# Optimization experiments

Hardware: AMD Instinct MI355X
Metric: run time of the kernel (lower is better)

The kernel has to match this reference:

```python
"""Bidirectional hybrid encoder trunk: DEPTH pre-RMSNorm residual layers, each a single parallel-branch mixer sub-layer.
Per layer: h = RMSNorm(x); one combined input projection h @ w_in is partitioned into
  A: dilated sliding-window attention (3 head groups with (window, dilation) = (128,1), (512,4), (2048,16), 8 heads x 128 each,
     64 strided keys per side + self, outputs of the groups combined per position/head by their softmax denominators)
  B: Hyena order-2 operator (3 width-3 centred-conv projections v, x1, x2; two implicit long filters per channel and direction,
     FFT convolution, forward + backward direction summed)
  C: differential attention (8 heads, two softmax maps per head, learned lambda, per-head RMSNorm), dense over all keys in 128-query blocks
  plus a SiLU gate path per branch and three per-channel sigmoid merge gates.
Each branch output * SiLU(gate path) is projected to D_MODEL, merged by its sigmoid gate, summed, then one output projection.
A T5 bucketed relative-position bias table (shared by all layers) is added to the logits of mixers A and C.
Input x: (BATCH, SEQ, D_MODEL) float32. Output: (BATCH, SEQ, D_MODEL).
"""
import math
import jax, jax.numpy as jnp
from jax import lax
import numpy as np

D_MODEL = 2048
BATCH = 1
SEQ = 8192
DEPTH = 4

BRANCH_WIDTH = 1024
N_BRANCH = 3
DIL_PAIRS = ((128, 1), (512, 4), (2048, 16))
N_DIL_GROUPS = 3
A_HEADS = 8
A_HEAD_DIM = 128
HY_BANDS = 16
HY_EMB_DIM = 1 + 2 * HY_BANDS
HY_FFN = 64
HY_ORDER = 2
HY_SHORT = 3
HY_TARGET = 1e-2
HY_FAST_PCT = 0.3
HY_SLOW_PCT = 1.5
C_HEADS = 8
C_QK_DIM = 64
C_V_DIM = 128
Q_BLOCK = 128
N_BUCKETS = 32
REL_MAX_DIST = 1024
N_BIAS_HEADS = N_DIL_GROUPS * A_HEADS + C_HEADS
NORM_EPS = 1e-6
NEG = -1e30

A_QKV_COLS = N_DIL_GROUPS * 3 * A_HEADS * A_HEAD_DIM
B_IN_COLS = (HY_ORDER + 1) * BRANCH_WIDTH
C_QKV_COLS = 2 * 2 * C_HEADS * C_QK_DIM + C_HEADS * C_V_DIM
MERGE_COLS = N_BRANCH * D_MODEL
COL_SIZES = (A_QKV_COLS, BRANCH_WIDTH, B_IN_COLS, BRANCH_WIDTH, C_QKV_COLS, BRANCH_WIDTH, MERGE_COLS)
IN_COLS = int(sum(COL_SIZES))
SPLITS = [int(s) for s in np.cumsum(COL_SIZES)[:-1]]


def rms_norm(x, g):
    xf = x.astype(jnp.float32)
    y = xf * lax.rsqrt(jnp.mean(xf * xf, axis=-1, keepdims=True) + NORM_EPS)
    return (y * g.astype(jnp.float32)).astype(x.dtype)


def t5_bucket(rel):
    """T5 bidirectional bucket of rel = key_pos - query_pos (int32)."""
    nb = N_BUCKETS // 2
    max_exact = nb // 2
    ret = (rel > 0).astype(jnp.int32) * nb
    n = jnp.abs(rel)
    nf = jnp.maximum(n, 1).astype(jnp.float32)
    large = max_exact + (jnp.log(nf / max_exact) / math.log(REL_MAX_DIST / max_exact) * (nb - max_exact)).astype(jnp.int32)
    large = jnp.minimum(large, nb - 1)
    return ret + jnp.where(n < max_exact, n, large)


def dilated_group(q, k, v, bias_tab, dil, reach):
    """q,k,v: (B,S,H,hd). Each query attends to positions i + dil*j, |j| <= reach.
    Keys are gathered by stride (residue classes mod dil), then banded blocks of size reach.
    Returns output (B,S,H,hd) and log-denominator (B,S,H)."""
    B, S, H, hd = q.shape
    n = S // dil
    blk = reach
    nb = -(-n // blk)
    n_pad = nb * blk

    def split_res(t):
        return t.reshape(B, n, dil, H, hd).transpose(0, 2, 3, 1, 4)

    qs, ks, vs = split_res(q), split_res(k), split_res(v)
    qb = jnp.pad(qs, ((0, 0), (0, 0), (0, 0), (0, n_pad - n), (0, 0))).reshape(B, dil, H, nb, blk, hd)

    def band(t):
        tp = jnp.pad(t, ((0, 0), (0, 0), (0, 0), (blk, n_pad - n + blk), (0, 0)))
        tb = tp.reshape(B, dil, H, nb + 2, blk, hd)
        return jnp.concatenate([tb[:, :, :, :-2], tb[:, :, :, 1:-1], tb[:, :, :, 2:]], axis=4)

    kb, vb = band(ks), band(vs)
    t_idx = jnp.arange(blk)[:, None]
    u_idx = jnp.arange(3 * blk)[None, :]
    rel = u_idx - blk - t_idx
    m_k = jnp.arange(nb)[:, None, None] * blk - blk + u_idx
    valid = (jnp.abs(rel) <= reach)[None] & (m_k >= 0) & (m_k < n)
    bias = bias_tab[t5_bucket(rel * dil)].astype(jnp.float32).transpose(2, 0, 1)
    scale = 1.0 / math.sqrt(hd)
    logits = jnp.einsum('bdhnqc,bdhnkc->bdhnqk', qb, kb, preferred_element_type=jnp.float32) * scale
    logits = jnp.where(valid[None, None, None], logits + bias[None, None, :, None], NEG)
    lse = jax.nn.logsumexp(logits, axis=-1)
    p = jnp.exp(logits - lse[..., None])
    o = jnp.einsum('bdhnqk,bdhnkc->bdhnqc', p.astype(v.dtype), vb)
    o = o.reshape(B, dil, H, n_pad, hd)[:, :, :, :n].transpose(0, 3, 1, 2, 4).reshape(B, S, H, hd)
    lse = lse.reshape(B, dil, H, n_pad)[..., :n].transpose(0, 3, 1, 2).reshape(B, S, H)
    return o, lse


def diff_attention(q, k, v, lam, bias_tab):
    """q,k: (B,S,H,2,dq); v: (B,S,H,dv); lam scalar; bias_tab (N_BUCKETS,H). Dense bidirectional, 128-query blocks."""
    B, S, H, _, dq = q.shape
    nqb = S // Q_BLOCK
    qb = q.reshape(B, nqb, Q_BLOCK, H, 2, dq).transpose(1, 0, 2, 3, 4, 5)
    kpos = jnp.arange(S)
    scale = 1.0 / math.sqrt(dq)

    def one_block(args):
        qblk, bi = args
        qpos = bi * Q_BLOCK + jnp.arange(Q_BLOCK)
        bias = bias_tab[t5_bucket(kpos[None, :] - qpos[:, None])].astype(jnp.float32).transpose(2, 0, 1)
        logits = jnp.einsum('bqhcd,bkhcd->bhcqk', qblk, k, preferred_element_type=jnp.float32) * scale
        p = jax.nn.softmax(logits + bias[None, :, None], axis=-1)
        a = p[:, :, 0] - lam * p[:, :, 1]
        return jnp.einsum('bhqk,bkhd->bqhd', a.astype(v.dtype), v)

    o = lax.map(one_block, (qb, jnp.arange(nqb)))
    return o.transpose(1, 0, 2, 3, 4).reshape(B, S, H, v.shape[-1])


def short_conv(u, w):
    """Centred depthwise conv of width HY_SHORT. u: (B,S,C), w: (HY_SHORT,C)."""
    C = u.shape[-1]
    pad = HY_SHORT // 2
    return lax.conv_general_dilated(u, w[:, None, :].astype(u.dtype), window_strides=(1,), padding=((pad, pad),),
                                    dimension_numbers=('NWC', 'WIO', 'NWC'), feature_group_count=C)


def hyena_filters(L, w1, b1, freq, w2, b2, w3):
    """Implicit filters for positions 0..L-1: (L, HY_ORDER, 2 directions, BRANCH_WIDTH) float32."""
    f32 = jnp.float32
    t = jnp.linspace(0.0, 1.0, L, dtype=f32)[:, None]
    w = 2.0 * math.pi * jnp.arange(L, dtype=f32)[:, None] / L
    fb = jnp.linspace(1e-4, HY_BANDS - 1, HY_BANDS, dtype=f32)[None]
    z = jnp.concatenate([t, jnp.cos(fb * w), -jnp.sin(fb * w)], axis=-1)
    freq = freq.astype(f32)
    hid = jnp.sin(freq[0] * (z @ w1.astype(f32) + b1.astype(f32)))
    hid = jnp.sin(freq[1] * (hid @ w2.astype(f32) + b2.astype(f32)))
    h = (hid @ w3.astype(f32)).reshape(L, HY_ORDER, 2, BRANCH_WIDTH)
    max_decay = math.log(HY_TARGET) / HY_FAST_PCT
    min_decay = math.log(HY_TARGET) / HY_SLOW_PCT
    deltas = jnp.linspace(min_decay, max_decay, BRANCH_WIDTH, dtype=f32)
    decay = jnp.exp(-t * jnp.abs(deltas)[None])
    return h * decay[:, None, None, :]


def fft_conv(z, h):
    """One-sided long convolution y[t] = sum_{s<=t} h[t-s] z[s]. z: (B,L,C) f32, h: (L,C) f32."""
    L = z.shape[1]
    n = 2 * L
    Z = jnp.fft.rfft(z, n=n, axis=1)
    Hf = jnp.fft.rfft(h, n=n, axis=0)
    return jnp.fft.irfft(Z * Hf[None], n=n, axis=1)[:, :L]


def bidir_long_conv(z, h_fwd, h_bwd, skip):
    zf = z.astype(jnp.float32)
    y = fft_conv(zf, h_fwd) + jnp.flip(fft_conv(jnp.flip(zf, 1), h_bwd), 1) + skip.astype(jnp.float32) * zf
    return y.astype(z.dtype)


def setup_inputs(seed: int = 0) -> dict:
    key = jax.random.key(seed)
    ks = jax.random.split(key, 20)
    f32 = jnp.float32
    nrm = lambda k, shape, s: jax.random.normal(k, shape, f32) * s
    return {
        "x": nrm(ks[0], (BATCH, SEQ, D_MODEL), 1.0),
        "norm_g": 1.0 + nrm(ks[1], (DEPTH, D_MODEL), 0.02),
        "final_g": 1.0 + nrm(ks[2], (D_MODEL,), 0.02),
        "w_in": nrm(ks[3], (DEPTH, D_MODEL, IN_COLS), D_MODEL ** -0.5),
        "merge_b": nrm(ks[4], (DEPTH, N_BRANCH, D_MODEL), 0.02),
        "rel_bias": nrm(ks[5], (N_BUCKETS, N_BIAS_HEADS), 0.2),
        "hy_conv": nrm(ks[6], (DEPTH, HY_SHORT, B_IN_COLS), HY_SHORT ** -0.5),
        "hy_w1": nrm(ks[7], (DEPTH, HY_EMB_DIM, HY_FFN), HY_EMB_DIM ** -0.5),
        "hy_b1": nrm(ks[8], (DEPTH, HY_FFN), 0.1),
        "hy_freq": 1.0 + nrm(ks[9], (DEPTH, 2, HY_FFN), 0.05),
        "hy_w2": nrm(ks[10], (DEPTH, HY_FFN, HY_FFN), HY_FFN ** -0.5),
        "hy_b2": nrm(ks[11], (DEPTH, HY_FFN), 0.1),
        "hy_w3": nrm(ks[12], (DEPTH, HY_FFN, HY_ORDER * 2 * BRANCH_WIDTH), 0.05 * HY_FFN ** -0.5),
        "hy_skip": nrm(ks[13], (DEPTH, HY_ORDER, BRANCH_WIDTH), 0.5),
        "diff_lam": nrm(ks[14], (DEPTH, 4, C_QK_DIM), 0.1),
        "diff_g": 1.0 + nrm(ks[15], (DEPTH, C_V_DIM), 0.02),
        "w_proj": nrm(ks[16], (DEPTH, N_BRANCH, BRANCH_WIDTH, D_MODEL), BRANCH_WIDTH ** -0.5),
        "w_out": nrm(ks[17], (DEPTH, D_MODEL, D_MODEL), D_MODEL ** -0.5),
    }


def reference(x, norm_g, final_g, w_in, merge_b, rel_bias, hy_conv, hy_w1, hy_b1, hy_freq, hy_w2, hy_b2, hy_w3,
              hy_skip, diff_lam, diff_g, w_proj, w_out):
    B, S, _ = x.shape
    W = BRANCH_WIDTH
    for l in range(DEPTH):
        h = rms_norm(x, norm_g[l])
        proj = h @ w_in[l]
        a_qkv, a_gate, b_in, b_gate, c_qkv, c_gate, merge = jnp.split(proj, SPLITS, axis=-1)

        a_qkv = a_qkv.reshape(B, S, N_DIL_GROUPS, 3, A_HEADS, A_HEAD_DIM)
        outs, lses = [], []
        for g, (win, dil) in enumerate(DIL_PAIRS):
            o_g, lse_g = dilated_group(a_qkv[:, :, g, 0], a_qkv[:, :, g, 1], a_qkv[:, :, g, 2],
                                       rel_bias[:, g * A_HEADS:(g + 1) * A_HEADS], dil, win // (2 * dil))
            outs.append(o_g)
            lses.append(lse_g)
        wts = jax.nn.softmax(jnp.stack(lses), axis=0)
        a_out = jnp.einsum('gbsh,gbshd->bshd', wts, jnp.stack(outs).astype(jnp.float32)).astype(x.dtype)
        a_out = a_out.reshape(B, S, W) * jax.nn.silu(a_gate)

        u = short_conv(b_in, hy_conv[l])
        v, x1, x2 = jnp.split(u, 3, axis=-1)
        filt = hyena_filters(S, hy_w1[l], hy_b1[l], hy_freq[l], hy_w2[l], hy_b2[l], hy_w3[l])
        z = v
        for o, gate in enumerate((x1, x2)):
            z = gate * bidir_long_conv(z, filt[:, o, 0], filt[:, o, 1], hy_skip[l, o])
        b_out = z * jax.nn.silu(b_gate)

        qk_w = 2 * C_HEADS * C_QK_DIM
        cq = c_qkv[..., :qk_w].reshape(B, S, C_HEADS, 2, C_QK_DIM)
        ck = c_qkv[..., qk_w:2 * qk_w].reshape(B, S, C_HEADS, 2, C_QK_DIM)
        cv = c_qkv[..., 2 * qk_w:].reshape(B, S, C_HEADS, C_V_DIM)
        lam_init = 0.8 - 0.6 * math.exp(-0.3 * l)
        dl = diff_lam[l].astype(jnp.float32)
        lam = jnp.exp(jnp.sum(dl[0] * dl[1])) - jnp.exp(jnp.sum(dl[2] * dl[3])) + lam_init
        c_o = diff_attention(cq, ck, cv, lam, rel_bias[:, N_DIL_GROUPS * A_HEADS:])
        c_o = rms_norm(c_o, diff_g[l]) * (1.0 - lam_init)
        c_out = c_o.reshape(B, S, W) * jax.nn.silu(c_gate)

        branches = jnp.stack([a_out, b_out, c_out], axis=2)
        proj_b = jnp.einsum('bsnw,nwd->bsnd', branches, w_proj[l])
        gates = jax.nn.sigmoid(merge.reshape(B, S, N_BRANCH, D_MODEL) + merge_b[l])
        y = jnp.sum(gates * proj_b, axis=2)
        x = x + y @ w_out[l]
    return rms_norm(x, final_g)
```

## Files before the change

### kernel.hip

```cpp
#include <hip/hip_runtime.h>
#include <hip/hip_cooperative_groups.h>
#include <cstdio>
namespace cg = cooperative_groups;
#define DI __device__ __forceinline__
#define LAS __attribute__((address_space(3)))
typedef unsigned short bf16_t;
typedef short bf16x8 __attribute__((ext_vector_type(8)));
typedef short s16x4 __attribute__((ext_vector_type(4)));
typedef float f32x4 __attribute__((ext_vector_type(4)));
typedef float f32x16 __attribute__((ext_vector_type(16)));
typedef float f32x2 __attribute__((ext_vector_type(2)));
typedef float cf __attribute__((ext_vector_type(2)));
typedef __bf16 bf16x2n __attribute__((ext_vector_type(2)));
typedef unsigned u32x2 __attribute__((ext_vector_type(2)));
typedef unsigned u32x4 __attribute__((ext_vector_type(4)));

DI unsigned pk2(float lo, float hi) { f32x2 v = {lo, hi}; return __builtin_bit_cast(unsigned, __builtin_convertvector(v, bf16x2n)); }
DI float bflo(unsigned u) { return __uint_as_float(u << 16); }
DI float bfhi(unsigned u) { return __uint_as_float(u & 0xffff0000u); }
DI float silu_f(float x) { return x / (1.0f + __expf(-x)); }
DI float sigm_f(float x) { return 1.0f / (1.0f + __expf(-x)); }

DI int tidx() { int t = threadIdx.x; asm volatile("" : "+v"(t)); return t; }

constexpr int S = 8192, D = 2048, NIN = 24576, DEPTH = 4;
constexpr int C_AGATE = 9216, C_BIN = 10240, C_BGATE = 13312, C_CQKV = 14336, C_CGATE = 17408, C_MERGE = 18432;
constexpr float LOG2E = 1.4426950408889634f;
constexpr int NTHR = 512, NWAVES = 8;
constexpr int LDS_MAIN = 143360, LDS_AUX = 16384, LDS_BYTES = LDS_MAIN + LDS_AUX;

constexpr size_t WS_WIN  = 0;
constexpr size_t WS_WPR  = WS_WIN  + (size_t)DEPTH * NIN * D * 2;
constexpr size_t WS_WOUT = WS_WPR  + (size_t)DEPTH * 3 * D * 1024 * 2;
constexpr size_t WS_SPEC = WS_WOUT + (size_t)DEPTH * D * D * 2;
constexpr size_t WS_HID2 = WS_SPEC + (size_t)DEPTH * 2 * 512 * 8208 * 16;
constexpr size_t WS_BIAS = WS_HID2 + (size_t)DEPTH * S * 64 * 4;
constexpr size_t WS_X    = WS_BIAS + 524288;
constexpr size_t WS_H    = WS_X    + (size_t)S * D * 4;
constexpr size_t WS_PROJ = WS_H    + (size_t)S * D * 2;
constexpr size_t WS_BINT = WS_PROJ + (size_t)S * NIN * 2;
constexpr size_t WS_VTA  = WS_BINT + (size_t)3072 * S * 4;
constexpr size_t WS_VTC  = WS_VTA  + (size_t)3 * 1024 * S * 2;
constexpr size_t WS_OA   = WS_VTC  + (size_t)1024 * S * 2;
constexpr size_t WS_LSEA = WS_OA   + (size_t)3 * S * 1024 * 4;
constexpr size_t WS_Z2T  = WS_LSEA + (size_t)3 * S * 8 * 4;
constexpr size_t WS_BR   = WS_Z2T  + (size_t)1024 * S * 4;
constexpr size_t WS_YF   = WS_BR   + (size_t)3 * S * 1024 * 2;
constexpr size_t WS_YB   = WS_YF   + (size_t)S * D * 4;
constexpr size_t WS_CTMP = WS_YB   + (size_t)S * D * 2;
constexpr size_t WS_BAR  = WS_CTMP + (size_t)S * 1024 * 4;
constexpr size_t WS_END  = WS_BAR + 16384;

struct Params {
    const float* in[18];
    float* out;
    unsigned char* ws;
    int ph_lo, ph_hi;
};
enum { I_X = 0, I_NORMG, I_FINALG, I_WIN, I_MERGEB, I_RELB, I_HYCONV, I_HYW1, I_HYB1, I_HYFREQ, I_HYW2, I_HYB2, I_HYW3, I_HYSKIP, I_DLAM, I_DG, I_WPROJ, I_WOUT };

namespace pg8 {
constexpr int BM = 256, BK = 64, HALF = 128, HTB = HALF * BK * 2, NXCD = 8, WGM = 8;
DI int lds_byte(int r, int c) { const int st = (r >> 4) * 2 + (c >> 5), rr = r & 15, cc = c & 31, ob = rr * 64 + cc * 2; return st * 1024 + (ob ^ (((ob >> 9) & 1) << 5)); }
DI void stage_rc(int b, int& R, int& C) { const int st = b / 1024, sb = b % 1024, swz = sb ^ (((sb >> 9) & 1) << 5); R = (st >> 1) * 16 + swz / 64; C = (st & 1) * 32 + (swz % 64) / 2; }
struct Unit { int pm, pn; };
struct Gemm { const bf16_t* A; const bf16_t* Bt; int M, N, K; };
struct StaticOrder {
    int nM, nN, nwg, G, c;
    DI void init(int M, int N, int G_, int c_) { nM = M / BM; nN = N / BM; nwg = nM * nN; G = G_; c = c_; }
    DI bool next(int i, Unit& u) const {
        const long L = (long)i * G + c; if (L >= nwg) return false;
        int wgid = (int)L; { const int q = nwg / NXCD, r = nwg % NXCD, xcd = wgid % NXCD, off = wgid / NXCD; wgid = (xcd < r ? xcd * (q + 1) : r * (q + 1) + (xcd - r) * q) + off; }
        const int nig = WGM * nN, gid = wgid / nig, fm = gid * WGM, gsz = (nM - fm) < WGM ? (nM - fm) : WGM;
        u.pm = fm + ((wgid % nig) % gsz); u.pn = (wgid % nig) / gsz; return true;
    }
};
template <class Epi, class Sched>
DI void gemm_phase(LAS unsigned char* lds, const Gemm g, const Sched& S, const Epi& E) {
    const int tid = tidx(), wid = __builtin_amdgcn_readfirstlane(tid >> 6), lane = tid & 63, wr = wid >> 2, wc = wid & 3, fr = lane & 15, fq = lane >> 4;
    const int K = g.K, nt = K / BK;
    unsigned voffA[2], voffB[2];
#pragma unroll
    for (int i = 0; i < 2; ++i) { int R, C; stage_rc(tid * 16 + i * 8192, R, C); voffA[i] = (unsigned)(R * K + C) * 2u; voffB[i] = (unsigned)(R * K + C) * 2u; }
    const size_t kstep = (size_t)(BK * 2);
    const size_t hstep = (size_t)HALF * K * 2;
    const size_t tstep = 2 * hstep;
    const unsigned ldsw = (unsigned)wid * 1024u;
    const int aoff = lds_byte(wr * 64 + fr, fq * 8), boff = lds_byte(wc * 32 + fr, fq * 8);
#define PG8_SA(b, h) (((b) * 2 + (h)) * HTB)
#define PG8_SB(b, h) ((4 + (b) * 2 + (h)) * HTB)
#define PG8_STAGE(bufoff, gbase, voff) do { _Pragma("unroll") for (int _i = 0; _i < 2; ++_i) \
        __builtin_amdgcn_global_load_lds((const unsigned*)((const char*)(gbase) + (voff)[_i]), (LAS unsigned*)(lds + (bufoff) + ldsw + _i * 8192), 16, 0, 0); } while (0)
#define PG8_LDA(dst, b, h) do { _Pragma("unroll") for (int m = 0; m < 4; ++m) _Pragma("unroll") for (int k = 0; k < 2; ++k) dst[m][k] = *(const LAS bf16x8*)(lds + PG8_SA(b, h) + aoff + m * 2048 + k * 1024); } while (0)
#define PG8_LDB(dst, b, h) do { _Pragma("unroll") for (int n = 0; n < 2; ++n) _Pragma("unroll") for (int k = 0; k < 2; ++k) dst[n][k] = *(const LAS bf16x8*)(lds + PG8_SB(b, h) + boff + n * 2048 + k * 1024); } while (0)
#define PG8_MMA(ai, bj, At, Bt) do { __builtin_amdgcn_s_setprio(1); _Pragma("unroll") for (int m = 0; m < 4; ++m) _Pragma("unroll") for (int n = 0; n < 2; ++n) _Pragma("unroll") for (int k = 0; k < 2; ++k) \
        acc[ai][bj][m][n] = __builtin_amdgcn_mfma_f32_16x16x32_bf16(Bt[n][k], At[m][k], acc[ai][bj][m][n], 0, 0, 0); __builtin_amdgcn_s_setprio(0); } while (0)
#define PG8_WAIT_V(n) asm volatile("s_waitcnt vmcnt(" #n ")" ::: "memory")
#define PG8_WAIT_L(n) asm volatile("s_waitcnt lgkmcnt(" #n ")" ::: "memory")
#define PG8_BAR __builtin_amdgcn_s_barrier()
#define PG8_SCHED __builtin_amdgcn_sched_barrier(0)
    Unit cur, nxt; int ui = 0;
    if (!S.next(0, cur)) return;
    f32x4 acc[2][2][4][2];
#pragma unroll
    for (int a = 0; a < 2; ++a)
#pragma unroll
        for (int b = 0; b < 2; ++b)
#pragma unroll
            for (int m = 0; m < 4; ++m)
#pragma unroll
                for (int n = 0; n < 2; ++n) acc[a][b][m][n] = (f32x4){0.f, 0.f, 0.f, 0.f};
    bf16x8 At[4][2], B0[2][2], B1[2][2];
    const char* cA = (const char*)g.A + (size_t)cur.pm * tstep; const char* cB = (const char*)g.Bt + (size_t)cur.pn * tstep;
    PG8_STAGE(PG8_SB(0, 0), cB, voffB); PG8_STAGE(PG8_SA(0, 0), cA, voffA); PG8_STAGE(PG8_SB(0, 1), cB + hstep, voffB); PG8_STAGE(PG8_SA(0, 1), cA + hstep, voffA);
    if (wr == 1) PG8_BAR;
    PG8_WAIT_V(4); PG8_BAR;
    PG8_STAGE(PG8_SB(1, 0), cB + kstep, voffB); PG8_STAGE(PG8_SA(1, 0), cA + kstep, voffA); PG8_STAGE(PG8_SB(1, 1), cB + hstep + kstep, voffB);
    PG8_WAIT_V(6); PG8_BAR;
    for (;;) {
        const bool has_next = S.next(ui + 1, nxt);
        const char* nA = has_next ? (const char*)g.A + (size_t)nxt.pm * tstep : cA; const char* nB = has_next ? (const char*)g.Bt + (size_t)nxt.pn * tstep : cB;
        for (int t = 0; t < nt; t += 2) {
            const bool last = (t == nt - 2);
            const char* a1 = cA + (size_t)(t + 1) * kstep;
            const char* a2 = last ? nA : cA + (size_t)(t + 2) * kstep; const char* b2 = last ? nB : cB + (size_t)(t + 2) * kstep;
            const char* a3 = a2 + kstep; const char* b3 = b2 + kstep;
            PG8_LDB(B0, 0, 0); PG8_SCHED; PG8_LDA(At, 0, 0); PG8_STAGE(PG8_SA(1, 1), a1 + hstep, voffA);
            PG8_WAIT_L(8); PG8_BAR; PG8_WAIT_L(0); PG8_MMA(0, 0, At, B0); PG8_BAR; PG8_SCHED;
            PG8_LDB(B1, 0, 1); PG8_STAGE(PG8_SB(0, 0), b2, voffB);
            PG8_BAR; PG8_WAIT_L(0); PG8_MMA(0, 1, At, B1); PG8_BAR;
            PG8_LDA(At, 0, 1); PG8_STAGE(PG8_SA(0, 0), a2, voffA);
            PG8_BAR; PG8_WAIT_L(0); PG8_MMA(1, 0, At, B0); PG8_BAR; PG8_SCHED;
            PG8_STAGE(PG8_SB(0, 1), b2 + hstep, voffB);
            PG8_WAIT_V(6); PG8_BAR; PG8_MMA(1, 1, At, B1); PG8_BAR;
            PG8_LDB(B0, 1, 0); PG8_SCHED; PG8_LDA(At, 1, 0); PG8_STAGE(PG8_SA(0, 1), a2 + hstep, voffA);
            PG8_WAIT_L(8); PG8_BAR; PG8_WAIT_L(0); PG8_MMA(0, 0, At, B0); PG8_BAR; PG8_SCHED;
            PG8_LDB(B1, 1, 1); PG8_STAGE(PG8_SB(1, 0), b3, voffB);
            PG8_BAR; PG8_WAIT_L(0); PG8_MMA(0, 1, At, B1); PG8_BAR;
            PG8_LDA(At, 1, 1); PG8_STAGE(PG8_SA(1, 0), a3, voffA);
            PG8_BAR; PG8_WAIT_L(0); PG8_MMA(1, 0, At, B0); PG8_BAR; PG8_SCHED;
            PG8_STAGE(PG8_SB(1, 1), b3 + hstep, voffB);
            PG8_WAIT_V(6); PG8_BAR; PG8_MMA(1, 1, At, B1); PG8_BAR;
        }
        E(acc, cur, wr, wc, fr, fq);
        if (!has_next) break;
#pragma unroll
        for (int a = 0; a < 2; ++a)
#pragma unroll
            for (int b = 0; b < 2; ++b)
#pragma unroll
                for (int m = 0; m < 4; ++m)
#pragma unroll
                    for (int n = 0; n < 2; ++n) acc[a][b][m][n] = (f32x4){0.f, 0.f, 0.f, 0.f};
        cur = nxt; cA = nA; cB = nB; ++ui;
    }
    PG8_WAIT_V(0);
    if (wr == 0) PG8_BAR;
    PG8_BAR;
#undef PG8_SA
#undef PG8_SB
#undef PG8_STAGE
#undef PG8_LDA
#undef PG8_LDB
#undef PG8_MMA
#undef PG8_WAIT_V
#undef PG8_WAIT_L
#undef PG8_BAR
#undef PG8_SCHED
}
}

struct EpiIn {
    bf16_t* proj; bf16_t* vta; bf16_t* vtc; float* bint;
    DI void operator()(const f32x4 (&acc)[2][2][4][2], const pg8::Unit& u, int wr, int wc, int fr, int fq) const {
        const int colt = u.pn * 256;
        int kind = 0;
        if (colt < C_AGATE) { if ((colt % 3072) >= 2048) kind = 1; }
        else if (colt >= C_BIN && colt < C_BGATE) kind = 2;
        else if (colt >= C_CQKV + 2048 && colt < C_CGATE) kind = 3;
        const int row0 = u.pm * 256 + wr * 64 + fr, col0 = colt + wc * 32 + 4 * fq;
        if (kind == 0) {
#pragma unroll
            for (int ai = 0; ai < 2; ++ai)
#pragma unroll
                for (int m = 0; m < 4; ++m) { bf16_t* rp = proj + (size_t)(row0 + ai * 128 + m * 16) * NIN + col0;
#pragma unroll
                    for (int bj = 0; bj < 2; ++bj)
#pragma unroll
                        for (int n = 0; n < 2; ++n) { const f32x4 a = acc[ai][bj][m][n]; u32x2 o = {pk2(a[0], a[1]), pk2(a[2], a[3])}; *(u32x2*)(rp + bj * 128 + n * 16) = o; } }
        } else if (kind == 2) {
#pragma unroll
            for (int ai = 0; ai < 2; ++ai)
#pragma unroll
                for (int m = 0; m < 4; ++m) { const int row = row0 + ai * 128 + m * 16;
#pragma unroll
                    for (int bj = 0; bj < 2; ++bj)
#pragma unroll
                        for (int n = 0; n < 2; ++n) { const f32x4 a = acc[ai][bj][m][n]; float* bp = bint + (size_t)(col0 + bj * 128 + n * 16 - C_BIN) * S + row;
#pragma unroll
                            for (int e = 0; e < 4; ++e) bp[(size_t)e * S] = a[e]; } }
        } else {
            int sh = 0; bf16_t* base;
            if (kind == 1) { const int g = colt / 3072; sh = 2 * g; base = vta + (ptrdiff_t)(g * 1024 - g * 3072 - 2048) * (ptrdiff_t)S; }
            else base = vtc - (ptrdiff_t)(C_CQKV + 2048) * (ptrdiff_t)S;
#pragma unroll
            for (int ai = 0; ai < 2; ++ai)
#pragma unroll
                for (int m = 0; m < 4; ++m) { const int row = row0 + ai * 128 + m * 16; const int prow = (kind == 3) ? ((row & ~12) | ((row & 4) << 1) | ((row & 8) >> 1)) : (((row & ((1 << sh) - 1)) * (S >> sh)) + (row >> sh));
#pragma unroll
                    for (int bj = 0; bj < 2; ++bj)
#pragma unroll
                        for (int n = 0; n < 2; ++n) { const f32x4 a = acc[ai][bj][m][n]; bf16_t* bp = base + (ptrdiff_t)(col0 + bj * 128 + n * 16) * (ptrdiff_t)S + prow;
                            const unsigned p0 = pk2(a[0], a[1]), p1 = pk2(a[2], a[3]);
                            bp[0] = (bf16_t)(p0 & 0xffff); bp[(size_t)S] = (bf16_t)(p0 >> 16); bp[(size_t)2 * S] = (bf16_t)(p1 & 0xffff); bp[(size_t)3 * S] = (bf16_t)(p1 >> 16); } }
        }
    }
};
struct ProjOrder {
    pg8::StaticOrder so;
    DI bool next(int i, pg8::Unit& u) const { pg8::Unit b; if (!so.next(i / 3, b)) return false; const int nb = i % 3; u.pm = b.pm + 32 * nb; u.pn = b.pn + 8 * nb; return true; }
};
struct EpiProj {
    const bf16_t* proj; const float* mb; float* yf; bf16_t* yb;
    DI void operator()(const f32x4 (&acc)[2][2][4][2], const pg8::Unit& u, int wr, int wc, int fr, int fq) const {
        const int nb = u.pm >> 5;
        const int row0 = (u.pm & 31) * 256 + wr * 64 + fr, col0 = (u.pn & 7) * 256 + wc * 32 + 4 * fq;
#pragma unroll
        for (int ai = 0; ai < 2; ++ai)
#pragma unroll
            for (int m = 0; m < 4; ++m) { const int row = row0 + ai * 128 + m * 16;
#pragma unroll
                for (int bj = 0; bj < 2; ++bj)
#pragma unroll
                    for (int n = 0; n < 2; ++n) { const int col = col0 + bj * 128 + n * 16; const f32x4 a = acc[ai][bj][m][n];
                        const u32x2 mg = *(const u32x2*)(proj + (size_t)row * NIN + C_MERGE + nb * D + col);
                        const f32x4 b4 = *(const f32x4*)(mb + nb * D + col);
                        f32x4 v;
                        v[0] = a[0] * sigm_f(bflo(mg[0]) + b4[0]); v[1] = a[1] * sigm_f(bfhi(mg[0]) + b4[1]);
                        v[2] = a[2] * sigm_f(bflo(mg[1]) + b4[2]); v[3] = a[3] * sigm_f(bfhi(mg[1]) + b4[3]);
                        float* yp = yf + (size_t)row * D + col;
                        if (nb > 0) v += *(const f32x4*)yp;
                        if (nb < 2) *(f32x4*)yp = v;
                        else { u32x2 o = {pk2(v[0], v[1]), pk2(v[2], v[3])}; *(u32x2*)(yb + (size_t)row * D + col) = o; } } }
    }
};
struct EpiOut {
    const float* xold; float* xnew;
    DI void operator()(const f32x4 (&acc)[2][2][4][2], const pg8::Unit& u, int wr, int wc, int fr, int fq) const {
        const int row0 = u.pm * 256 + wr * 64 + fr, col0 = u.pn * 256 + wc * 32 + 4 * fq;
#pragma unroll
        for (int ai = 0; ai < 2; ++ai)
#pragma unroll
            for (int m = 0; m < 4; ++m) { const int row = row0 + ai * 128 + m * 16;
#pragma unroll
                for (int bj = 0; bj < 2; ++bj)
#pragma unroll
                    for (int n = 0; n < 2; ++n) { const size_t o = (size_t)row * D + col0 + bj * 128 + n * 16;
                        *(f32x4*)(xnew + o) = *(const f32x4*)(xold + o) + acc[ai][bj][m][n]; } }
    }
};
DI float wave_sum(float v) {
#pragma unroll
    for (int o = 1; o < 64; o <<= 1) v += __shfl_xor(v, o);
    return v;
}
DI int crow(int reg, int h) { return (reg & 3) + 8 * (reg >> 2) + 4 * h; }
DI bf16x8 pack8(const f32x16& x, const int s) {
    u32x4 p;
    p[0] = pk2(x[8 * s + 0], x[8 * s + 1]); p[1] = pk2(x[8 * s + 2], x[8 * s + 3]);
    p[2] = pk2(x[8 * s + 4], x[8 * s + 5]); p[3] = pk2(x[8 * s + 6], x[8 * s + 7]);
    return __builtin_bit_cast(bf16x8, p);
}
#define MFMA32(a, b, c) __builtin_amdgcn_mfma_f32_32x32x16_bf16((a), (b), (c), 0, 0, 0)

DI void transpose_item(const float* Wsrc, int K, int N, bf16_t* WT, LAS float* scr, int item, int lane) {
    const int nblk = N / 64, kb = item / nblk, nb = item % nblk, k0 = 64 * kb, n0 = 64 * nb;
    const int lr = lane >> 4, lc = (lane & 15) * 4;
    f32x4 v[16];
#pragma unroll
    for (int i = 0; i < 16; ++i) v[i] = *(const f32x4*)(Wsrc + (size_t)(k0 + 4 * i + lr) * N + n0 + lc);
#pragma unroll
    for (int i = 0; i < 16; ++i) { LAS float* d = scr + (4 * i + lr) * 65 + lc; d[0] = v[i][0]; d[1] = v[i][1]; d[2] = v[i][2]; d[3] = v[i][3]; }
    __builtin_amdgcn_wave_barrier();
    const int c = lane & 7;
#pragma unroll
    for (int j = 0; j < 8; ++j) { const int n = (lane >> 3) + 8 * j; const LAS float* s = scr + (8 * c) * 65 + n;
        u32x4 o; o[0] = pk2(s[0 * 65], s[1 * 65]); o[1] = pk2(s[2 * 65], s[3 * 65]); o[2] = pk2(s[4 * 65], s[5 * 65]); o[3] = pk2(s[6 * 65], s[7 * 65]);
        *(u32x4*)(WT + (size_t)(n0 + n) * K + k0 + 8 * c) = o; }
    __builtin_amdgcn_wave_barrier();
}
DI int t5_bucket(int rel) {
    const int ret = rel > 0 ? 16 : 0; const int n = rel < 0 ? -rel : rel;
    const float nf = (float)(n > 1 ? n : 1);
    int large = 8 + (int)(logf(nf / 8.0f) / 4.852030263919617f * 8.0f);
    large = large < 15 ? large : 15;
    return ret + (n < 8 ? n : large);
}
DI void phase_prologue(const Params& p, LAS unsigned char* lds) {
    const int tid = tidx(), wave = tid >> 6, lane = tid & 63;
    const int gw = blockIdx.x * NWAVES + wave, NGW = gridDim.x * NWAVES;
    LAS float* scr = (LAS float*)(lds + wave * 16640);
    bf16_t* win_t = (bf16_t*)(p.ws + WS_WIN); bf16_t* wpr_t = (bf16_t*)(p.ws + WS_WPR); bf16_t* wout_t = (bf16_t*)(p.ws + WS_WOUT);
    constexpr int IT_IN = (D / 64) * (NIN / 64), IT_PR = (1024 / 64) * (D / 64), IT_OUT = (D / 64) * (D / 64);
    constexpr int TOT = DEPTH * IT_IN + DEPTH * 3 * IT_PR + DEPTH * IT_OUT;
    for (int it = gw; it < TOT; it += NGW) {
        int r = it;
        if (r < DEPTH * IT_IN) { const int l = r / IT_IN; transpose_item(p.in[I_WIN] + (size_t)l * D * NIN, D, NIN, win_t + (size_t)l * NIN * D, scr, r % IT_IN, lane); continue; }
        r -= DEPTH * IT_IN;
        if (r < DEPTH * 3 * IT_PR) { const int l = r / IT_PR; transpose_item(p.in[I_WPROJ] + (size_t)l * 1024 * D, 1024, D, wpr_t + (size_t)l * D * 1024, scr, r % IT_PR, lane); continue; }
        r -= DEPTH * 3 * IT_PR;
        { const int l = r / IT_OUT; transpose_item(p.in[I_WOUT] + (size_t)l * D * D, D, D, wout_t + (size_t)l * D * D, scr, r % IT_OUT, lane); }
    }
    float* bias = (float*)(p.ws + WS_BIAS);
    for (int i = blockIdx.x * NTHR + tid; i < 32 * 2049; i += gridDim.x * NTHR) {
        const int hd = i / 2049, rel = (i % 2049) - 1024;
        bias[i] = p.in[I_RELB][t5_bucket(rel) * 32 + hd] * LOG2E;
    }
    __syncthreads();
    LAS float* zemb = (LAS float*)lds;
    LAS float* h1 = (LAS float*)(lds + 2048);
    float* hid2 = (float*)(p.ws + WS_HID2);
    for (int rb = blockIdx.x; rb < S / 8; rb += gridDim.x) {
        const int rl = tid >> 6, j = tid & 63, i = rb * 8 + rl;
        if (j < 33) {
            float z;
            if (j == 0) z = (float)i / 8191.0f;
            else { const int k = (j - 1) & 15; const float fb = 1e-4f + (float)k * ((15.0f - 1e-4f) / 15.0f); const float w = 6.283185307179586f * (float)i / 8192.0f; const float a = fb * w; z = (j <= 16) ? cosf(a) : -sinf(a); }
            zemb[rl * 36 + j] = z;
        }
        __syncthreads();
        for (int l = 0; l < DEPTH; ++l) {
            float a1 = p.in[I_HYB1][l * 64 + j];
            for (int e = 0; e < 33; ++e) a1 += zemb[rl * 36 + e] * p.in[I_HYW1][(l * 33 + e) * 64 + j];
            h1[rl * 64 + j] = sinf(p.in[I_HYFREQ][(l * 2 + 0) * 64 + j] * a1);
            __syncthreads();
            float a2 = p.in[I_HYB2][l * 64 + j];
            for (int e = 0; e < 64; ++e) a2 += h1[rl * 64 + e] * p.in[I_HYW2][(l * 64 + e) * 64 + j];
            hid2[((size_t)l * S + i) * 64 + j] = sinf(p.in[I_HYFREQ][(l * 2 + 1) * 64 + j] * a2);
            __syncthreads();
        }
    }
}

#define XI(i) ((i) + ((i) >> 4) + ((i) >> 8))
DI cf cmul(cf a, cf b) { return (cf){a.x * b.x - a.y * b.y, a.x * b.y + a.y * b.x}; }
DI cf twid(float frac) { return (cf){__builtin_amdgcn_cosf(frac), -__builtin_amdgcn_sinf(frac)}; }
DI cf twidc(float frac) { return (cf){__builtin_amdgcn_cosf(frac), __builtin_amdgcn_sinf(frac)}; }
DI void fwd4(cf& a0, cf& a1, cf& a2, cf& a3) {
    const cf s02 = a0 + a2, d02 = a0 - a2, s13 = a1 + a3, d13 = a1 - a3;
    a0 = s02 + s13; a2 = s02 - s13;
    a1 = (cf){d02.x + d13.y, d02.y - d13.x};
    a3 = (cf){d02.x - d13.y, d02.y + d13.x};
}
DI void inv4(cf& b0, cf& b1, cf& b2, cf& b3) {
    const cf s02 = b0 + b2, d02 = b0 - b2, s13 = b1 + b3, d13 = b1 - b3;
    b0 = s02 + s13; b2 = s02 - s13;
    b1 = (cf){d02.x - d13.y, d02.y + d13.x};
    b3 = (cf){d02.x + d13.y, d02.y - d13.x};
}
template <int LOGM> DI void fwd_r4_pass(LAS cf* X, int tid) {
    asm volatile("" : "+v"(tid));
    constexpr int M = 1 << LOGM, q = M >> 2;
#pragma unroll 2
    for (int t = tid; t < 4096; t += NTHR) {
        const int j = t & (q - 1), base = (t >> (LOGM - 2)) * M + j;
        cf a0 = X[XI(base)], a1 = X[XI(base + q)], a2 = X[XI(base + 2 * q)], a3 = X[XI(base + 3 * q)];
        fwd4(a0, a1, a2, a3);
        const cf w1 = twid((float)j * (1.0f / M)), w2 = cmul(w1, w1), w3 = cmul(w2, w1);
        X[XI(base)] = a0; X[XI(base + q)] = cmul(a1, w1); X[XI(base + 2 * q)] = cmul(a2, w2); X[XI(base + 3 * q)] = cmul(a3, w3);
    }
}
template <int LOGM> DI void inv_r4_pass(LAS cf* X, int tid) {
    asm volatile("" : "+v"(tid));
    constexpr int M = 1 << LOGM, q = M >> 2;
#pragma unroll 2
    for (int t = tid; t < 4096; t += NTHR) {
        const int j = t & (q - 1), base = (t >> (LOGM - 2)) * M + j;
        const cf w1 = twidc((float)j * (1.0f / M)), w2 = cmul(w1, w1), w3 = cmul(w2, w1);
        cf b0 = X[XI(base)], b1 = cmul(X[XI(base + q)], w1), b2 = cmul(X[XI(base + 2 * q)], w2), b3 = cmul(X[XI(base + 3 * q)], w3);
        inv4(b0, b1, b2, b3);
        X[XI(base)] = b0; X[XI(base + q)] = b1; X[XI(base + 2 * q)] = b2; X[XI(base + 3 * q)] = b3;
    }
}
template <int LOGM> DI void fwd16(cf (&v)[16], int j) {
    constexpr int M = 1 << LOGM, q = M >> 4;
#pragma unroll
    for (int n = 0; n < 4; ++n) {
        fwd4(v[n], v[n + 4], v[n + 8], v[n + 12]);
        const cf w1 = twid((float)(j + n * q) * (1.0f / M)), w2 = cmul(w1, w1), w3 = cmul(w2, w1);
        v[n + 4] = cmul(v[n + 4], w1); v[n + 8] = cmul(v[n + 8], w2); v[n + 12] = cmul(v[n + 12], w3);
    }
    const cf u1 = twid((float)j * (4.0f / M)), u2 = cmul(u1, u1), u3 = cmul(u2, u1);
#pragma unroll
    for (int m = 0; m < 4; ++m) {
        fwd4(v[4 * m], v[4 * m + 1], v[4 * m + 2], v[4 * m + 3]);
        v[4 * m + 1] = cmul(v[4 * m + 1], u1); v[4 * m + 2] = cmul(v[4 * m + 2], u2); v[4 * m + 3] = cmul(v[4 * m + 3], u3);
    }
}
template <int LOGM> DI void inv16(cf (&v)[16], int j) {
    constexpr int M = 1 << LOGM, q = M >> 4;
    const cf u1 = twidc((float)j * (4.0f / M)), u2 = cmul(u1, u1), u3 = cmul(u2, u1);
#pragma unroll
    for (int m = 0; m < 4; ++m) {
        v[4 * m + 1] = cmul(v[4 * m + 1], u1); v[4 * m + 2] = cmul(v[4 * m + 2], u2); v[4 * m + 3] = cmul(v[4 * m + 3], u3);
        inv4(v[4 * m], v[4 * m + 1], v[4 * m + 2], v[4 * m + 3]);
    }
#pragma unroll
    for (int n = 0; n < 4; ++n) {
        const cf w1 = twidc((float)(j + n * q) * (1.0f / M)), w2 = cmul(w1, w1), w3 = cmul(w2, w1);
        v[n + 4] = cmul(v[n + 4], w1); v[n + 8] = cmul(v[n + 8], w2); v[n + 12] = cmul(v[n + 12], w3);
        inv4(v[n], v[n + 4], v[n + 8], v[n + 12]);
    }
}
template <int LOGM> DI void fwd_r16_pass(LAS cf* X, int tid) {
    asm volatile("" : "+v"(tid));
    constexpr int M = 1 << LOGM, q = M >> 4;
#pragma unroll 1
    for (int t = tid; t < 1024; t += NTHR) {
        const int j = t & (q - 1), base = (t >> (LOGM - 4)) * M + j;
        cf v[16];
#pragma unroll
        for (int n = 0; n < 16; ++n) v[n] = X[XI(base + n * q)];
        fwd16<LOGM>(v, j);
#pragma unroll
        for (int n = 0; n < 16; ++n) X[XI(base + n * q)] = v[n];
    }
}
template <int LOGM> DI void inv_r16_pass(LAS cf* X, int tid) {
    asm volatile("" : "+v"(tid));
    constexpr int M = 1 << LOGM, q = M >> 4;
#pragma unroll 1
    for (int t = tid; t < 1024; t += NTHR) {
        const int j = t & (q - 1), base = (t >> (LOGM - 4)) * M + j;
        cf v[16];
#pragma unroll
        for (int n = 0; n < 16; ++n) v[n] = X[XI(base + n * q)];
        inv16<LOGM>(v, j);
#pragma unroll
        for (int n = 0; n < 16; ++n) X[XI(base + n * q)] = v[n];
    }
}
DI int rev4(int pp) { const unsigned br = __brev((unsigned)pp) >> 18; return (int)(((br & 0x2AAAu) >> 1) | ((br & 0x1555u) << 1)); }
DI void fft_forward(LAS cf* X, int tid) {
    fwd_r4_pass<14>(X, tid); __syncthreads();
    fwd_r16_pass<12>(X, tid); __syncthreads();
    fwd_r16_pass<8>(X, tid); __syncthreads();
    fwd_r16_pass<4>(X, tid); __syncthreads();
}
constexpr int SPEC_STRIDE = 8208;
DI void fft_conv(LAS cf* X, const f32x4* spec, int tid) {
    fft_forward(X, tid);
#pragma unroll 2
    for (int r = 0; r < 16; ++r) {
        const int k = tid + NTHR * r; const int pp = rev4(k);
        const f32x4 sp = spec[k]; const cf P = (cf){sp[0], sp[1]}, Mq = (cf){sp[2], sp[3]};
        const cf z = X[XI(pp)];
        if (k == 0) { X[XI(pp)] = cmul(z, P) + cmul((cf){z.x, -z.y}, Mq); }
        else { const int pm = rev4(16384 - k); const cf zm = X[XI(pm)];
            const cf y = cmul(z, P) + cmul((cf){zm.x, -zm.y}, Mq);
            const cf t = cmul((cf){zm.x, -zm.y}, P) + cmul(z, Mq);
            X[XI(pp)] = y; X[XI(pm)] = (cf){t.x, -t.y}; }
    }
    if (tid == 0) { const int pp = rev4(8192); const f32x4 sp = spec[8192]; const cf z = X[XI(pp)]; X[XI(pp)] = cmul(z, (cf){sp[0], sp[1]}) + cmul((cf){z.x, -z.y}, (cf){sp[2], sp[3]}); }
    __syncthreads();
    inv_r16_pass<4>(X, tid); __syncthreads();
    inv_r16_pass<8>(X, tid); __syncthreads();
    inv_r16_pass<12>(X, tid); __syncthreads();
    inv_r4_pass<14>(X, tid); __syncthreads();
}

DI void spectra_item(const Params& p, int item, LAS unsigned char* lds) {
    int tid = tidx(); asm volatile("" : "+v"(tid));
    const int l = item >> 10, o = (item >> 9) & 1, pr = item & 511, a = 2 * pr;
    LAS cf* X = (LAS cf*)lds; LAS float* aux = (LAS float*)(lds + LDS_MAIN);
    if (tid < 256) { const int j = tid >> 2, e = tid & 3; aux[tid] = p.in[I_HYW3][(size_t)(l * 64 + j) * 4096 + (o * 2 + (e >> 1)) * 1024 + a + (e & 1)]; }
    __syncthreads();
    const float mind = -3.0701134573253943f, maxd = -15.350567286626972f;
    const float da = fabsf(mind + (float)a * ((maxd - mind) / 1023.0f)), db = fabsf(mind + (float)(a + 1) * ((maxd - mind) / 1023.0f));
    const float* hid2 = (const float*)(p.ws + WS_HID2) + (size_t)l * S * 64;
    const float ska = p.in[I_HYSKIP][(l * 2 + o) * 1024 + a], skb = p.in[I_HYSKIP][(l * 2 + o) * 1024 + a + 1];
#pragma unroll 1
    for (int r = 0; r < 16; ++r) {
        const int i = tid + NTHR * r;
        const f32x4* hr = (const f32x4*)(hid2 + (size_t)i * 64);
        float d0 = 0.f, d1 = 0.f, d2 = 0.f, d3 = 0.f;
#pragma unroll
        for (int jj = 0; jj < 16; ++jj) { const f32x4 hv = hr[jj];
#pragma unroll
            for (int e = 0; e < 4; ++e) { const f32x4 wv = *(const LAS f32x4*)(aux + (jj * 4 + e) * 4); d0 += hv[e] * wv[0]; d1 += hv[e] * wv[1]; d2 += hv[e] * wv[2]; d3 += hv[e] * wv[3]; } }
        const float ti = (float)i / 8191.0f; const float ea = __expf(-ti * da), eb = __expf(-ti * db);
        const float fa = d0 * ea, fb = d1 * eb, ba = d2 * ea, bb = d3 * eb;
        if (i == 0) { X[XI(0)] = (cf){fa + ba + ska, fb + bb + skb}; X[XI(8192)] = (cf){0.f, 0.f}; }
        else { X[XI(i)] = (cf){fa, fb}; X[XI(16384 - i)] = (cf){ba, bb}; }
    }
    __syncthreads();
    fft_forward(X, tid);
    f32x4* spec = (f32x4*)(p.ws + WS_SPEC) + (size_t)item * SPEC_STRIDE;
    const float sc = 0.5f / 16384.0f;
    for (int r = 0; r < 17; ++r) {
        const int k = tid + NTHR * r; if (k > 8192) break;
        const cf F = X[XI(rev4(k))], Fm = X[XI(rev4((16384 - k) & 16383))];
        const cf Fc = (cf){Fm.x, -Fm.y};
        const cf Ha = (F + Fc) * 0.5f, tt = (F - Fc) * 0.5f; const cf Hb = (cf){tt.y, -tt.x};
        const cf P = (Ha + Hb) * sc, Mq = (Ha - Hb) * sc;
        spec[k] = (f32x4){P.x, P.y, Mq.x, Mq.y};
    }
    __syncthreads();
}

DI float conv3(const float* row, int t, float w0, float w1, float w2) {
    const float c = row[t]; const float pv = t > 0 ? row[t - 1] : 0.f; const float nx = t < S - 1 ? row[t + 1] : 0.f;
    return w0 * pv + w1 * c + w2 * nx;
}
DI void hyena_item(const Params& p, int l, int pr, LAS unsigned char* lds) {
    int tid = tidx(); asm volatile("" : "+v"(tid)); const int a = 2 * pr;
    LAS cf* X = (LAS cf*)lds;
    const float* bint = (const float*)(p.ws + WS_BINT);
    const float* cw = p.in[I_HYCONV] + (size_t)l * 3 * 3072;
    float w[3][2][3];
#pragma unroll
    for (int wh = 0; wh < 3; ++wh)
#pragma unroll
        for (int c = 0; c < 2; ++c)
#pragma unroll
            for (int k = 0; k < 3; ++k) w[wh][c][k] = cw[k * 3072 + wh * 1024 + a + c];
    const f32x4* spec = (const f32x4*)(p.ws + WS_SPEC);
#pragma unroll 2
    for (int r = 0; r < 16; ++r) { const int t = tid + NTHR * r;
        X[XI(t)] = (cf){conv3(bint + (size_t)a * S, t, w[0][0][0], w[0][0][1], w[0][0][2]), conv3(bint + (size_t)(a + 1) * S, t, w[0][1][0], w[0][1][1], w[0][1][2])};
        X[XI(t + 8192)] = (cf){0.f, 0.f}; }
    __syncthreads();
    fft_conv(X, spec + (size_t)((l * 2 + 0) * 512 + pr) * SPEC_STRIDE, tid);
#pragma unroll 2
    for (int r = 0; r < 16; ++r) { const int t = tid + NTHR * r; const cf y = X[XI(t)];
        X[XI(t)] = (cf){y.x * conv3(bint + (size_t)(1024 + a) * S, t, w[1][0][0], w[1][0][1], w[1][0][2]), y.y * conv3(bint + (size_t)(1024 + a + 1) * S, t, w[1][1][0], w[1][1][1], w[1][1][2])};
        X[XI(t + 8192)] = (cf){0.f, 0.f}; }
    __syncthreads();
    fft_conv(X, spec + (size_t)((l * 2 + 1) * 512 + pr) * SPEC_STRIDE, tid);
    float* z2t = (float*)(p.ws + WS_Z2T);
#pragma unroll 2
    for (int r = 0; r < 16; ++r) { const int t = tid + NTHR * r; const cf y = X[XI(t)];
        z2t[(size_t)a * S + t] = y.x * conv3(bint + (size_t)(2048 + a) * S, t, w[2][0][0], w[2][0][1], w[2][0][2]);
        z2t[(size_t)(a + 1) * S + t] = y.y * conv3(bint + (size_t)(2048 + a + 1) * S, t, w[2][1][0], w[2][1][1], w[2][1][2]); }
    __syncthreads();
}
DI void phase_rmsnorm(const float* x, const float* g, bf16_t* hout, float* fout) {
    const int tid = tidx(), wave = tid >> 6, lane = tid & 63;
    for (int row = blockIdx.x * NWAVES + wave; row < S; row += gridDim.x * NWAVES) {
        const f32x4* xr = (const f32x4*)(x + (size_t)row * D) + lane;
        f32x4 v[8]; float s = 0.f;
#pragma unroll
        for (int j = 0; j < 8; ++j) { v[j] = xr[64 * j]; s += (v[j][0] * v[j][0] + v[j][1] * v[j][1]) + (v[j][2] * v[j][2] + v[j][3] * v[j][3]); }
        const float rstd = rsqrtf(wave_sum(s) * (1.0f / D) + 1e-6f);
#pragma unroll
        for (int j = 0; j < 8; ++j) { const f32x4 gg = ((const f32x4*)g)[lane + 64 * j]; const f32x4 y = v[j] * rstd * gg;
            if (hout) { u32x2 o = {pk2(y[0], y[1]), pk2(y[2], y[3])}; ((u32x2*)(hout + (size_t)row * D))[lane + 64 * j] = o; }
            else ((f32x4*)(fout + (size_t)row * D))[lane + 64 * j] = y; }
    }
}

constexpr int KROW = 144, KBUF = 64 * KROW, VBUF = 128 * KROW;
DI void qk_half(const LAS unsigned char* kb_, const bf16x8 (&qf)[4], int r, int hh, f32x16& s) {
#pragma unroll
    for (int i = 0; i < 16; ++i) s[i] = 0.f;
#pragma unroll
    for (int ks = 0; ks < 4; ++ks) { const bf16x8 a = *(const LAS bf16x8*)(kb_ + r * KROW + 32 * ks + 16 * hh); s = MFMA32(a, qf[ks], s); }
}
DI void softmax_pv_half(f32x16& s, const LAS unsigned char* vb_, const LAS float* btab, int k0, int q0w, int r, int hh, float cs, float& m, float& lsum, f32x16 (&O)[4]) {
    const int q = q0w + r;
    const int relmin = k0 - q0w - 31, relmax = k0 + 31 - q0w;
    const bool far = (relmin >= 1024 || relmax <= -1024);
    float bc = 0.f, csx = cs;
    if (far) { bc = btab[relmin >= 1024 ? 2048 : 0]; }
    else {
        if (relmin >= -1024 && relmax <= 1024) {
            const LAS float* bp = btab + (k0 - q + 1024 + 4 * hh);
#pragma unroll
            for (int i = 0; i < 16; ++i) s[i] = s[i] * cs + bp[(i & 3) + 8 * (i >> 2)];
        } else {
#pragma unroll
            for (int i = 0; i < 16; ++i) { const int rel = k0 + crow(i, hh) - q; const int i0 = min(max(rel, -1024), 1024) + 1024; s[i] = s[i] * cs + btab[i0]; }
        }
        csx = 1.0f;
    }
    float mx = s[0];
#pragma unroll
    for (int i = 1; i < 16; ++i) mx = fmaxf(mx, s[i]);
    mx = mx * csx + bc;
    mx = fmaxf(mx, __shfl_xor(mx, 32));
    if (__any(mx > m + 8.0f)) {
        const float mnew = fmaxf(m, mx), alpha = __builtin_amdgcn_exp2f(m - mnew);
        m = mnew; lsum *= alpha;
#pragma unroll
        for (int db = 0; db < 4; ++db) O[db] *= alpha;
    }
    const float c2 = bc - m;
    float rs0 = 0.f, rs1 = 0.f;
#pragma unroll
    for (int i = 0; i < 16; i += 2) { s[i] = __builtin_amdgcn_exp2f(s[i] * csx + c2); s[i + 1] = __builtin_amdgcn_exp2f(s[i + 1] * csx + c2); rs0 += s[i]; rs1 += s[i + 1]; }
    lsum += rs0 + rs1;
#pragma unroll
    for (int ss = 0; ss < 2; ++ss) {
        const bf16x8 pf = pack8(s, ss);
#pragma unroll
        for (int db = 0; db < 4; ++db) {
            const bf16x8 vf = *(const LAS bf16x8*)(vb_ + (32 * db + r) * KROW + (16 * ss + 8 * hh) * 2);
            O[db] = MFMA32(vf, pf, O[db]);
        }
    }
}
DI void diff_flash(const bf16_t* proj, const bf16_t* vtc, int h, int c, int q0w, LAS unsigned char* lds, const LAS float* btab, f32x16 (&O)[4]) {
    int tid = tidx(); asm volatile("" : "+v"(tid)); const int lane = tid & 63, r = lane & 31, hh = lane >> 5;
    constexpr int NT = S / 64;
    bf16x8 qf[4];
    { const bf16_t* qp = proj + (size_t)(q0w + r) * NIN + C_CQKV + h * 128 + c * 64 + 8 * hh;
#pragma unroll
      for (int ks = 0; ks < 4; ++ks) qf[ks] = *(const bf16x8*)(qp + 16 * ks); }
#pragma unroll
    for (int db = 0; db < 4; ++db)
#pragma unroll
        for (int i = 0; i < 16; ++i) O[db][i] = 0.f;
    float m = -1e30f, lsum = 0.f;
    const float cs = 0.125f * LOG2E;
    const bf16_t* kg = proj + C_CQKV + 1024 + h * 128 + c * 64 + (size_t)(tid >> 3) * NIN + (tid & 7) * 8;
    const bf16_t* vg = vtc + (size_t)(h * 128 + (tid >> 3)) * S + (tid & 7) * 8;
    const int kst = (tid >> 3) * KROW + (tid & 7) * 16;
    LAS unsigned char* Kb = lds; LAS unsigned char* Vb = lds + 3 * KBUF;
    u32x4 kr = *(const u32x4*)kg, v0 = *(const u32x4*)vg, v1 = *(const u32x4*)(vg + (size_t)64 * S);
    __syncthreads();
    *(LAS u32x4*)(Kb + kst) = kr; *(LAS u32x4*)(Vb + kst) = v0; *(LAS u32x4*)(Vb + 64 * KROW + kst) = v1;
    kr = *(const u32x4*)(kg + (size_t)64 * NIN);
    *(LAS u32x4*)(Kb + KBUF + kst) = kr;
    __syncthreads();
    f32x16 sA, sB;
    qk_half(Kb, qf, r, hh, sA);
    int kc = 0, kn = KBUF, kw = 2 * KBUF;
#pragma unroll 1
    for (int t = 0; t < NT; ++t) {
        if (t + 2 < NT) kr = *(const u32x4*)(kg + (size_t)(t + 2) * 64 * NIN);
        if (t + 1 < NT) { v0 = *(const u32x4*)(vg + (t + 1) * 64); v1 = *(const u32x4*)(vg + (size_t)64 * S + (t + 1) * 64); }
        const LAS unsigned char* vb_ = Vb + (t & 1) * VBUF;
        qk_half(Kb + kc + 32 * KROW, qf, r, hh, sB);
        softmax_pv_half(sA, vb_, btab, t * 64, q0w, r, hh, cs, m, lsum, O);
        if (t + 1 < NT) qk_half(Kb + kn, qf, r, hh, sA);
        softmax_pv_half(sB, vb_ + 64, btab, t * 64 + 32, q0w, r, hh, cs, m, lsum, O);
        if (t + 2 < NT) *(LAS u32x4*)(Kb + kw + kst) = kr;
        if (t + 1 < NT) { LAS unsigned char* vn = Vb + ((t + 1) & 1) * VBUF; *(LAS u32x4*)(vn + kst) = v0; *(LAS u32x4*)(vn + 64 * KROW + kst) = v1; }
        __syncthreads();
        const int tmp = kc; kc = kn; kn = kw; kw = tmp;
    }
    const float lt = lsum + __shfl_xor(lsum, 32), inv = 1.0f / lt;
#pragma unroll
    for (int db = 0; db < 4; ++db) O[db] *= inv;
}
DI void diffattn_item(const Params& p, int l, int item, LAS unsigned char* lds) {
    int tid = tidx(); asm volatile("" : "+v"(tid)); const int wave = __builtin_amdgcn_readfirstlane(tid >> 6), lane = tid & 63, r = lane & 31, hh = lane >> 5;
    const int qt = item >> 3, h = item & 7, q0w = qt * 256 + wave * 32;
    LAS float* btab = (LAS float*)(lds + LDS_MAIN);
    const float* bias = (const float*)(p.ws + WS_BIAS) + (24 + h) * 2049;
    for (int i = tid; i < 2049; i += NTHR) btab[i] = bias[i];
    const float* dl = p.in[I_DLAM] + l * 256;
    float d01 = 0.f, d23 = 0.f;
    for (int i = 0; i < 64; ++i) { d01 += dl[i] * dl[64 + i]; d23 += dl[128 + i] * dl[192 + i]; }
    const float lam_init = 0.8f - 0.6f * expf(-0.3f * (float)l);
    const float lam = expf(d01) - expf(d23) + lam_init;
    const bf16_t* proj = (const bf16_t*)(p.ws + WS_PROJ); const bf16_t* vtc = (const bf16_t*)(p.ws + WS_VTC);
    f32x16 O0[4];
    const int q = q0w + r;
    float* ctmp = (float*)(p.ws + WS_CTMP) + (size_t)q * 1024 + h * 128 + 4 * hh;
    diff_flash(proj, vtc, h, 0, q0w, lds, btab, O0);
#pragma unroll
    for (int db = 0; db < 4; ++db)
#pragma unroll
        for (int i4 = 0; i4 < 4; ++i4) { f32x4 o = {O0[db][4 * i4], O0[db][4 * i4 + 1], O0[db][4 * i4 + 2], O0[db][4 * i4 + 3]}; *(f32x4*)(ctmp + 32 * db + 8 * i4) = o; }
    diff_flash(proj, vtc, h, 1, q0w, lds, btab, O0);
    float ss = 0.f;
#pragma unroll
    for (int db = 0; db < 4; ++db)
#pragma unroll
        for (int i4 = 0; i4 < 4; ++i4) { const f32x4 o0 = *(const f32x4*)(ctmp + 32 * db + 8 * i4);
#pragma unroll
            for (int e = 0; e < 4; ++e) { const float o = o0[e] - lam * O0[db][4 * i4 + e]; O0[db][4 * i4 + e] = o; ss += o * o; } }
    ss += __shfl_xor(ss, 32);
    const float rn = rsqrtf(ss * (1.0f / 128.0f) + 1e-6f) * (1.0f - lam_init);
    const float* dg = p.in[I_DG] + l * 128;
    bf16_t* cout = (bf16_t*)(p.ws + WS_BR) + (size_t)2 * S * 1024;
#pragma unroll
    for (int db = 0; db < 4; ++db)
#pragma unroll
        for (int i4 = 0; i4 < 4; ++i4) {
            const int d0 = 32 * db + 8 * i4 + 4 * hh;
            const f32x4 g4 = *(const f32x4*)(dg + d0);
            const u32x2 gt = *(const u32x2*)(proj + (size_t)q * NIN + C_CGATE + h * 128 + d0);
            const float y0 = O0[db][4 * i4 + 0] * rn * g4[0] * silu_f(bflo(gt[0])), y1 = O0[db][4 * i4 + 1] * rn * g4[1] * silu_f(bfhi(gt[0]));
            const float y2 = O0[db][4 * i4 + 2] * rn * g4[2] * silu_f(bflo(gt[1])), y3 = O0[db][4 * i4 + 3] * rn * g4[3] * silu_f(bfhi(gt[1]));
            u32x2 o = {pk2(y0, y1), pk2(y2, y3)};
            *(u32x2*)(cout + (size_t)q * 1024 + h * 128 + d0) = o;
        }
    __syncthreads();
}

DI void mixA_wave_item(const Params& p, int wi, int lane) {
    asm volatile("" : "+v"(lane));
    const int g = wi >> 11, rem = wi & 2047, h = rem >> 8, qb = rem & 255;
    const int sh = 2 * g, n = S >> sh, nbq = 256 >> sh, res = qb / nbq, m0 = (qb % nbq) * 32;
    const int r = lane & 31, hh = lane >> 5;
    const bf16_t* proj = (const bf16_t*)(p.ws + WS_PROJ);
    const int qpos = ((m0 + r) << sh) + res;
    bf16x8 qf[8];
    { const bf16_t* qp = proj + (size_t)qpos * NIN + g * 3072 + h * 128 + 8 * hh;
#pragma unroll
      for (int ks = 0; ks < 8; ++ks) qf[ks] = *(const bf16x8*)(qp + 16 * ks); }
    f32x16 O[4];
#pragma unroll
    for (int db = 0; db < 4; ++db)
#pragma unroll
        for (int i = 0; i < 16; ++i) O[db][i] = 0.f;
    float m = -1e30f, lsum = 0.f;
    const float cs = 0.08838834764831845f * LOG2E;
    const float* bias = (const float*)(p.ws + WS_BIAS) + (g * 8 + h) * 2049 + 1024;
    const bf16_t* vt = (const bf16_t*)(p.ws + WS_VTA) + (size_t)((g * 8 + h) * 128) * S + res * n;
#pragma unroll
    for (int kb = 0; kb < 5; ++kb) {
        const int mk0r = m0 - 64 + 32 * kb;
        const bool blk_ok = (mk0r >= 0) && (mk0r < n);
        const int mk0 = blk_ok ? mk0r : m0;
        const int kpos = ((mk0 + r) << sh) + res;
        const bf16_t* kp = proj + (size_t)kpos * NIN + g * 3072 + 1024 + h * 128 + 8 * hh;
        f32x16 s;
#pragma unroll
        for (int i = 0; i < 16; ++i) s[i] = 0.f;
#pragma unroll
        for (int ks = 0; ks < 8; ++ks) { const bf16x8 a = *(const bf16x8*)(kp + 16 * ks); s = MFMA32(a, qf[ks], s); }
        float mx = -INFINITY;
#pragma unroll
        for (int i = 0; i < 16; ++i) { const int rel = mk0r + crow(i, hh) - (m0 + r); const bool valid = blk_ok && (rel <= 64) && (rel >= -64);
            const int bi = min(max(rel << sh, -1024), 1024);
            const float v = valid ? (s[i] * cs + bias[bi]) : -INFINITY; s[i] = v; mx = fmaxf(mx, v); }
        mx = fmaxf(mx, __shfl_xor(mx, 32));
        const float mnew = fmaxf(m, mx), alpha = __builtin_amdgcn_exp2f(m - mnew);
        m = mnew;
        float rs = 0.f;
#pragma unroll
        for (int i = 0; i < 16; ++i) { s[i] = __builtin_amdgcn_exp2f(s[i] - mnew); rs += s[i]; }
        lsum = lsum * alpha + rs;
#pragma unroll
        for (int db = 0; db < 4; ++db) O[db] *= alpha;
#pragma unroll
        for (int sidx = 0; sidx < 2; ++sidx) {
            const bf16x8 pf = pack8(s, sidx);
#pragma unroll
            for (int db = 0; db < 4; ++db) {
                const bf16_t* vp = vt + (size_t)(32 * db + r) * S + mk0 + 16 * sidx + 4 * hh;
                const s16x4 lo = *(const s16x4*)vp, hi = *(const s16x4*)(vp + 8);
                const bf16x8 vf = __builtin_shufflevector(lo, hi, 0, 1, 2, 3, 4, 5, 6, 7);
                O[db] = MFMA32(vf, pf, O[db]);
            }
        }
    }
    const float lt = lsum + __shfl_xor(lsum, 32), inv = 1.0f / lt;
    float* oa = (float*)(p.ws + WS_OA) + ((size_t)g * S + qpos) * 1024 + h * 128;
#pragma unroll
    for (int db = 0; db < 4; ++db)
#pragma unroll
        for (int i4 = 0; i4 < 4; ++i4) {
            const int d0 = 32 * db + 8 * i4 + 4 * hh;
            f32x4 o = {O[db][4 * i4] * inv, O[db][4 * i4 + 1] * inv, O[db][4 * i4 + 2] * inv, O[db][4 * i4 + 3] * inv};
            *(f32x4*)(oa + d0) = o;
        }
    if (hh == 0) ((float*)(p.ws + WS_LSEA))[((size_t)g * S + qpos) * 8 + h] = m + __log2f(lt);
}

DI void phase_post(const Params& p, LAS unsigned char* lds) {
    const int tid = tidx();
    const bf16_t* proj = (const bf16_t*)(p.ws + WS_PROJ);
    bf16_t* aout = (bf16_t*)(p.ws + WS_BR); bf16_t* bout = aout + (size_t)S * 1024;
    const float* oa = (const float*)(p.ws + WS_OA); const float* lse = (const float*)(p.ws + WS_LSEA);
    for (int idx = blockIdx.x * NTHR + tid; idx < S * 256; idx += gridDim.x * NTHR) {
        const int pos = idx >> 8, c4 = idx & 255, h = c4 >> 5, col = c4 * 4;
        const float l0 = lse[((size_t)0 * S + pos) * 8 + h], l1 = lse[((size_t)1 * S + pos) * 8 + h], l2 = lse[((size_t)2 * S + pos) * 8 + h];
        const float mx = fmaxf(l0, fmaxf(l1, l2));
        const float w0 = __builtin_amdgcn_exp2f(l0 - mx), w1 = __builtin_amdgcn_exp2f(l1 - mx), w2 = __builtin_amdgcn_exp2f(l2 - mx);
        const float inv = 1.0f / (w0 + w1 + w2);
        const f32x4 o0 = *(const f32x4*)(oa + ((size_t)0 * S + pos) * 1024 + col), o1 = *(const f32x4*)(oa + ((size_t)1 * S + pos) * 1024 + col), o2 = *(const f32x4*)(oa + ((size_t)2 * S + pos) * 1024 + col);
        const f32x4 o = (o0 * w0 + o1 * w1 + o2 * w2) * inv;
        const u32x2 gt = *(const u32x2*)(proj + (size_t)pos * NIN + C_AGATE + col);
        u32x2 ov = {pk2(o[0] * silu_f(bflo(gt[0])), o[1] * silu_f(bfhi(gt[0]))), pk2(o[2] * silu_f(bflo(gt[1])), o[3] * silu_f(bfhi(gt[1])))};
        *(u32x2*)(aout + (size_t)pos * 1024 + col) = ov;
    }
    LAS float* tile = (LAS float*)lds;
    const float* z2t = (const float*)(p.ws + WS_Z2T);
    for (int it = blockIdx.x; it < 128 * 16; it += gridDim.x) {
        const int t0 = (it >> 4) * 64, c0 = (it & 15) * 64;
        __syncthreads();
#pragma unroll
        for (int k = 0; k < 2; ++k) { const int e = tid + NTHR * k; const int ci = e >> 4, t4 = (e & 15) * 4;
            const f32x4 v = *(const f32x4*)(z2t + (size_t)(c0 + ci) * S + t0 + t4);
            tile[ci * 65 + t4] = v[0]; tile[ci * 65 + t4 + 1] = v[1]; tile[ci * 65 + t4 + 2] = v[2]; tile[ci * 65 + t4 + 3] = v[3]; }
        __syncthreads();
#pragma unroll
        for (int k = 0; k < 2; ++k) { const int e = tid + NTHR * k; const int ti = e >> 4, cc = (e & 15) * 4;
            const u32x2 gt = *(const u32x2*)(proj + (size_t)(t0 + ti) * NIN + C_BGATE + c0 + cc);
            const float y0 = tile[(cc + 0) * 65 + ti] * silu_f(bflo(gt[0])), y1 = tile[(cc + 1) * 65 + ti] * silu_f(bfhi(gt[0]));
            const float y2 = tile[(cc + 2) * 65 + ti] * silu_f(bflo(gt[1])), y3 = tile[(cc + 3) * 65 + ti] * silu_f(bfhi(gt[1]));
            u32x2 ov = {pk2(y0, y1), pk2(y2, y3)};
            *(u32x2*)(bout + (size_t)(t0 + ti) * 1024 + c0 + cc) = ov; }
    }
    __syncthreads();
}

#ifndef REP_GEMMIN
#define REP_GEMMIN 1
#endif
#ifndef REP_DIFF
#define REP_DIFF 1
#endif
#ifndef REP_HYENA
#define REP_HYENA 1
#endif
#ifndef REP_MIXA
#define REP_MIXA 1
#endif
#ifndef REP_PRO
#define REP_PRO 1
#endif
#ifndef REP_SPEC
#define REP_SPEC 1
#endif
#ifndef REP_PROJ
#define REP_PROJ 1
#endif
constexpr int NPH = 2 + 6 * DEPTH + 1;
typedef const Params __attribute__((address_space(4)))* ParamsK;
DI Params ldp(ParamsK pc) {
    asm volatile("" : "+s"(pc));
    Params q;
#pragma unroll
    for (int i = 0; i < 18; ++i) q.in[i] = pc->in[i];
    q.out = pc->out; q.ws = pc->ws; q.ph_lo = pc->ph_lo; q.ph_hi = pc->ph_hi;
    return q;
}
DI void run_phase(ParamsK pc, int ph, LAS unsigned char* lds) {
    if (ph == 0) { for (int rep = 0; rep < REP_PRO; ++rep) { const Params p = ldp(pc); phase_prologue(p, lds); __syncthreads(); } return; }
    if (ph == 1) { for (int rep = 0; rep < REP_SPEC; ++rep) { const Params p = ldp(pc); for (int it = blockIdx.x; it < DEPTH * 2 * 512; it += gridDim.x) spectra_item(p, it, lds); } return; }
    if (ph == NPH - 1) { const Params p = ldp(pc); phase_rmsnorm((const float*)(p.ws + WS_X), p.in[I_FINALG], nullptr, p.out); return; }
    const int l = (ph - 2) / 6, sp = (ph - 2) % 6;
    if (sp == 0) { const Params p = ldp(pc); phase_rmsnorm((l == 0) ? p.in[I_X] : (const float*)(p.ws + WS_X), p.in[I_NORMG] + l * D, (bf16_t*)(p.ws + WS_H), nullptr); return; }
    if (sp == 1) {
        const Params p = ldp(pc);
        pg8::Gemm g{(const bf16_t*)(p.ws + WS_H), (const bf16_t*)(p.ws + WS_WIN) + (size_t)l * NIN * D, S, NIN, D};
        pg8::StaticOrder so; so.init(S, NIN, gridDim.x, blockIdx.x);
        EpiIn e{(bf16_t*)(p.ws + WS_PROJ), (bf16_t*)(p.ws + WS_VTA), (bf16_t*)(p.ws + WS_VTC), (float*)(p.ws + WS_BINT)};
#pragma unroll 1
        for (int rep = 0; rep < REP_GEMMIN; ++rep) { pg8::gemm_phase(lds, g, so, e); __syncthreads(); }
        return;
    }
    if (sp == 2) {
#pragma unroll 1
        for (int it = blockIdx.x; it < 256 + 512 + 768; it += gridDim.x) {
            int l2 = l; asm volatile("" : "+s"(l2));
            const Params p = ldp(pc);
            if (it < 256) { for (int rep = 0; rep < REP_DIFF; ++rep) diffattn_item(p, l2, it, lds); }
            else if (it < 768) { for (int rep = 0; rep < REP_HYENA; ++rep) hyena_item(p, l2, it - 256, lds); }
            else { for (int rep = 0; rep < REP_MIXA; ++rep) mixA_wave_item(p, (it - 768) * NWAVES + (tidx() >> 6), tidx() & 63); }
        }
        return;
    }
    if (sp == 3) { const Params p = ldp(pc); phase_post(p, lds); return; }
    if (sp == 4) {
#pragma unroll 1
        for (int rep = 0; rep < REP_PROJ; ++rep) {
            const Params p = ldp(pc);
            pg8::Gemm g{(const bf16_t*)(p.ws + WS_BR), (const bf16_t*)(p.ws + WS_WPR) + (size_t)(l * 3) * D * 1024, 3 * S, 3 * D, 1024};
            ProjOrder po; po.so.init(S, D, gridDim.x, blockIdx.x);
            EpiProj e{(const bf16_t*)(p.ws + WS_PROJ), p.in[I_MERGEB] + (size_t)l * 3 * D, (float*)(p.ws + WS_YF), (bf16_t*)(p.ws + WS_YB)};
            pg8::gemm_phase(lds, g, po, e);
            __syncthreads();
        }
        return;
    }
    {
        const Params p = ldp(pc);
        pg8::Gemm g{(const bf16_t*)(p.ws + WS_YB), (const bf16_t*)(p.ws + WS_WOUT) + (size_t)l * D * D, S, D, D};
        pg8::StaticOrder so; so.init(S, D, gridDim.x, blockIdx.x);
        EpiOut e{(l == 0) ? p.in[I_X] : (const float*)(p.ws + WS_X), (float*)(p.ws + WS_X)};
        pg8::gemm_phase(lds, g, so, e);
    }
}


#define XB_TMO      128
#define XB_XCNT(j)  (256  + 64 * (j))
#define XB_XSUB(j)  (1280 + 64 * (j))
#define XB_XGEN(j)  (2304 + 64 * (j))
#define XB_TOP      3328
#define XB_TOPGEN   3392
#define XCD_BAR_WORDS 3456
#define XB_SPIN_CAP (1u << 18)
DI unsigned xb_ld(unsigned* p)              { return __hip_atomic_load(p, __ATOMIC_RELAXED, __HIP_MEMORY_SCOPE_AGENT); }
DI unsigned xb_add(unsigned* p, unsigned v) { return __hip_atomic_fetch_add(p, v, __ATOMIC_RELAXED, __HIP_MEMORY_SCOPE_AGENT); }
DI unsigned xb_xcc_id() { return (unsigned)__builtin_amdgcn_s_getreg((3 << 11) | 20) & 0xFu; }
#define XB_SPIN(cond, bar) do { unsigned _sp = 0; while (cond) { __builtin_amdgcn_s_sleep(1); \
    if ((++_sp & 255u) == 0u) { if (xb_ld(&(bar)[XB_TMO])) break; if (_sp > XB_SPIN_CAP) { atomicAdd(&(bar)[XB_TMO], 1u); break; } } } } while (0)
struct XcdBarrier { unsigned* bar; unsigned x; volatile LAS unsigned* st; };
DI XcdBarrier xcd_barrier_post(unsigned* bar, volatile LAS unsigned* st) {
    XcdBarrier b; b.bar = bar; b.x = xb_xcc_id(); b.st = st;
    if (threadIdx.x == 0) (void)xb_add(&bar[XB_XCNT(b.x)], 1u);
    return b;
}
DI void xcd_barrier_complete(unsigned* bar, unsigned x, unsigned& nloc, unsigned& nx) {
    const unsigned G = gridDim.x * gridDim.y * gridDim.z;
    unsigned sum, cnt, mine, sp = 0u;
    for (;;) {
        sum = 0u; cnt = 0u; mine = 0u;
#pragma unroll
        for (unsigned j = 0; j < 16; ++j) { const unsigned c = xb_ld(&bar[XB_XCNT(j)]); sum += c; cnt += (c > 0u) ? 1u : 0u; mine = (j == x) ? c : mine; }
        if (sum == G) break;
        __builtin_amdgcn_s_sleep(1);
        if ((++sp & 255u) == 0u) { if (xb_ld(&bar[XB_TMO])) break; if (sp > XB_SPIN_CAP) { atomicAdd(&bar[XB_TMO], 1u); break; } }
    }
    nloc = mine > 0u ? mine : 1u; nx = cnt > 0u ? cnt : 1u;
}
DI void xcd_barrier(const XcdBarrier& b) {
    asm volatile("s_waitcnt vmcnt(0)" ::: "memory");
    __syncthreads();
    if (threadIdx.x == 0) {
        unsigned* bar = b.bar;
        __builtin_amdgcn_s_waitcnt(0);
        unsigned nloc = b.st[0], nx = b.st[1];
        if (nloc == 0u) { xcd_barrier_complete(bar, b.x, nloc, nx); b.st[0] = nloc; b.st[1] = nx; }
        const unsigned old = xb_add(&bar[XB_XSUB(b.x)], 1u);
        const unsigned gen = old / nloc;
        if (old + 1u == (gen + 1u) * nloc) {
            __builtin_amdgcn_fence(__ATOMIC_RELEASE, "agent");
            asm volatile("s_waitcnt vmcnt(0)" ::: "memory");
            const unsigned og = xb_add(&bar[XB_TOP], 1u);
            const unsigned tg = og / nx;
            if (og + 1u == (tg + 1u) * nx) xb_add(&bar[XB_TOPGEN], 1u);
            else XB_SPIN(xb_ld(&bar[XB_TOPGEN]) == tg, bar);
            __builtin_amdgcn_fence(__ATOMIC_ACQUIRE, "agent");
            xb_add(&bar[XB_XGEN(b.x)], 1u);
            asm volatile("s_waitcnt vmcnt(0)" ::: "memory");
        } else {
            XB_SPIN(xb_ld(&bar[XB_XGEN(b.x)]) == gen, bar);
            __builtin_amdgcn_fence(__ATOMIC_ACQUIRE, "agent");
            asm volatile("s_waitcnt vmcnt(0)" ::: "memory");
        }
    }
    __syncthreads();
}

__global__ void __launch_bounds__(512, 2) mega_kernel(Params p) {
#if defined(__HIP_DEVICE_COMPILE__)
    extern __shared__ __attribute__((aligned(16))) unsigned char shm[];
    LAS unsigned char* lds = (LAS unsigned char*)shm;
    cg::grid_group grid = cg::this_grid();
    const int ph_lo = p.ph_lo, ph_hi = p.ph_hi;
    volatile LAS unsigned* st = (volatile LAS unsigned*)(lds + LDS_BYTES - 16);
    if (threadIdx.x == 0) { st[0] = 0u; st[1] = 0u; }
    __syncthreads();
    const XcdBarrier xb = xcd_barrier_post((unsigned*)(p.ws + WS_BAR), st);
#pragma unroll 1
    for (int ph = ph_lo; ph < ph_hi; ++ph) {
        ParamsK pc = (ParamsK)__builtin_amdgcn_kernarg_segment_ptr();
        run_phase(pc, ph, lds);
        if (ph + 1 < ph_hi) { if (ph == ph_lo) grid.sync(); else xcd_barrier(xb); }
    }
#endif
}

#ifndef N_LAUNCH_MODE
#define N_LAUNCH_MODE 1
#endif
extern "C" void kernel_launch(void* const* d_in, const int* in_sizes, int n_in, void* d_out, int out_size, void* d_ws, size_t ws_size, hipStream_t stream) {
    static int grid = 0;
    if (grid == 0) {
        int dev = 0, cus = 0;
        if (hipGetDevice(&dev) != hipSuccess || hipDeviceGetAttribute(&cus, hipDeviceAttributeMultiprocessorCount, dev) != hipSuccess) { fprintf(stderr, "kernel_launch: device query failed\n"); grid = -1; return; }
        if (hipFuncSetAttribute((const void*)mega_kernel, hipFuncAttributeMaxDynamicSharedMemorySize, LDS_BYTES) != hipSuccess) { fprintf(stderr, "kernel_launch: hipFuncSetAttribute failed\n"); grid = -1; return; }
        int per_cu = 0;
        if (hipOccupancyMaxActiveBlocksPerMultiprocessor(&per_cu, (const void*)mega_kernel, NTHR, LDS_BYTES) != hipSuccess || per_cu < 1) { fprintf(stderr, "kernel_launch: occupancy query says %d\n", per_cu); (void)hipGetLastError(); }
        if (n_in != 18 || ws_size < WS_END) { fprintf(stderr, "kernel_launch: n_in %d ws %zu (need %zu)\n", n_in, ws_size, (size_t)WS_END); grid = -1; return; }
        grid = cus;
    }
    if (grid < 0) return;
    Params p{};
    for (int i = 0; i < 18; ++i) p.in[i] = (const float*)d_in[i];
    p.out = (float*)d_out; p.ws = (unsigned char*)d_ws;
    if (hipMemsetAsync((unsigned char*)d_ws + WS_BAR, 0, 16384, stream) != hipSuccess) { fprintf(stderr, "kernel_launch: memset of barrier words failed\n"); return; }
#if N_LAUNCH_MODE == 1
    p.ph_lo = 0; p.ph_hi = NPH;
    void* args[] = {&p};
    hipError_t e = hipLaunchCooperativeKernel((const void*)mega_kernel, dim3(grid), dim3(NTHR), args, LDS_BYTES, stream);
    if (e != hipSuccess) fprintf(stderr, "cooperative launch failed: %s (grid %d)\n", hipGetErrorString(e), grid);
#else
    for (int ph = 0; ph < NPH; ++ph) {
        p.ph_lo = ph; p.ph_hi = ph + 1;
        hipLaunchKernelGGL(mega_kernel, dim3(grid), dim3(NTHR), LDS_BYTES, stream, p);
    }
#endif
}
```

Before: 10.13 ms.

## Precompute Hyena filter basis via split-bf16 MFMA, vectorize GEMM epilogues, tune FFT strides

Adds a new phase that computes the Hyena implicit-filter projection (hid2 @ w3) for all layers with MFMA, using a hi/lo bf16 split to keep near-fp32 accuracy. The result goes into a large new workspace buffer, and spectra_item now reads it instead of doing a per-item scalar dot product. The input-GEMM epilogue permutes B rows so each lane holds 8 contiguous columns, which allows 16-byte stores. It also transposes tiles through LDS so the transposed outputs (bint, vtc, vta) are written as coalesced vector stores. The proj and out epilogues batch their global loads, FFT passes use constexpr padded strides, and several loops unroll further. The cost is extra workspace memory traffic for the precomputed table and one more phase with its grid sync.

```diff
diff --git a/kernel.hip b/kernel.hip
--- a/kernel.hip
+++ b/kernel.hip
@@ -49,7 +49,8 @@
 constexpr size_t WS_YB   = WS_YF   + (size_t)S * D * 4;
 constexpr size_t WS_CTMP = WS_YB   + (size_t)S * D * 2;
 constexpr size_t WS_BAR  = WS_CTMP + (size_t)S * 1024 * 4;
-constexpr size_t WS_END  = WS_BAR + 16384;
+constexpr size_t WS_TT   = WS_BAR + 16384;
+constexpr size_t WS_END  = WS_TT + (size_t)DEPTH * 4096 * S * 4;
 
 struct Params {
     const float* in[18];
@@ -63,6 +64,7 @@
 constexpr int BM = 256, BK = 64, HALF = 128, HTB = HALF * BK * 2, NXCD = 8, WGM = 8;
 DI int lds_byte(int r, int c) { const int st = (r >> 4) * 2 + (c >> 5), rr = r & 15, cc = c & 31, ob = rr * 64 + cc * 2; return st * 1024 + (ob ^ (((ob >> 9) & 1) << 5)); }
 DI void stage_rc(int b, int& R, int& C) { const int st = b / 1024, sb = b % 1024, swz = sb ^ (((sb >> 9) & 1) << 5); R = (st >> 1) * 16 + swz / 64; C = (st & 1) * 32 + (swz % 64) / 2; }
+DI int perm32(int rho) { const int n = rho >> 4, i = rho & 15; return 8 * (i >> 2) + 4 * n + (i & 3); }
 struct Unit { int pm, pn; };
 struct Gemm { const bf16_t* A; const bf16_t* Bt; int M, N, K; };
 struct StaticOrder {
@@ -81,7 +83,7 @@
     const int K = g.K, nt = K / BK;
     unsigned voffA[2], voffB[2];
 #pragma unroll
-    for (int i = 0; i < 2; ++i) { int R, C; stage_rc(tid * 16 + i * 8192, R, C); voffA[i] = (unsigned)(R * K + C) * 2u; voffB[i] = (unsigned)(R * K + C) * 2u; }
+    for (int i = 0; i < 2; ++i) { int R, C; stage_rc(tid * 16 + i * 8192, R, C); const int Rb = Epi::PERM ? ((R & ~31) + perm32(R & 31)) : R; voffA[i] = (unsigned)(R * K + C) * 2u; voffB[i] = (unsigned)(Rb * K + C) * 2u; }
     const size_t kstep = (size_t)(BK * 2);
     const size_t hstep = (size_t)HALF * K * 2;
     const size_t tstep = 2 * hstep;
@@ -171,48 +173,71 @@
 }
 
 struct EpiIn {
-    bf16_t* proj; bf16_t* vta; bf16_t* vtc; float* bint;
+    static constexpr bool PERM = true;
+    bf16_t* proj; bf16_t* vta; bf16_t* vtc; float* bint; LAS unsigned char* tlds;
     DI void operator()(const f32x4 (&acc)[2][2][4][2], const pg8::Unit& u, int wr, int wc, int fr, int fq) const {
         const int colt = u.pn * 256;
         int kind = 0;
         if (colt < C_AGATE) { if ((colt % 3072) >= 2048) kind = 1; }
         else if (colt >= C_BIN && colt < C_BGATE) kind = 2;
         else if (colt >= C_CQKV + 2048 && colt < C_CGATE) kind = 3;
-        const int row0 = u.pm * 256 + wr * 64 + fr, col0 = colt + wc * 32 + 4 * fq;
+        const int row0 = u.pm * 256 + wr * 64 + fr, col0 = colt + wc * 32 + 8 * fq;
         if (kind == 0) {
 #pragma unroll
             for (int ai = 0; ai < 2; ++ai)
 #pragma unroll
                 for (int m = 0; m < 4; ++m) { bf16_t* rp = proj + (size_t)(row0 + ai * 128 + m * 16) * NIN + col0;
 #pragma unroll
-                    for (int bj = 0; bj < 2; ++bj)
-#pragma unroll
-                        for (int n = 0; n < 2; ++n) { const f32x4 a = acc[ai][bj][m][n]; u32x2 o = {pk2(a[0], a[1]), pk2(a[2], a[3])}; *(u32x2*)(rp + bj * 128 + n * 16) = o; } }
-        } else if (kind == 2) {
+                    for (int bj = 0; bj < 2; ++bj) { const f32x4 a = acc[ai][bj][m][0], b = acc[ai][bj][m][1];
+                        u32x4 o = {pk2(a[0], a[1]), pk2(a[2], a[3]), pk2(b[0], b[1]), pk2(b[2], b[3])}; *(u32x4*)(rp + bj * 128) = o; } }
+        } else if (kind == 1 && colt >= 2 * 3072) {
+            bf16_t* base = vta + (ptrdiff_t)(2 * 1024 - 2 * 3072 - 2048) * (ptrdiff_t)S;
+#pragma unroll
+            for (int ai = 0; ai < 2; ++ai) { const int prow = fr * (S >> 4) + ((u.pm * 256 + ai * 128 + wr * 64) >> 4);
+#pragma unroll
+                for (int bj = 0; bj < 2; ++bj)
+#pragma unroll
+                    for (int n = 0; n < 2; ++n)
+#pragma unroll
+                        for (int e = 0; e < 4; ++e) { u32x2 o = {pk2(acc[ai][bj][0][n][e], acc[ai][bj][1][n][e]), pk2(acc[ai][bj][2][n][e], acc[ai][bj][3][n][e])};
+                            *(u32x2*)(base + (ptrdiff_t)(col0 + bj * 128 + n * 4 + e) * (ptrdiff_t)S + prow) = o; } }
+        } else {
+            const int lane = fr + 16 * fq, wave = wr * 4 + wc;
+            LAS float* tl = (LAS float*)(tlds + wave * 2304);
+            const int cl = lane >> 1, hs = lane & 1;
+            const int colg = colt + wc * 32 + cl;
 #pragma unroll
             for (int ai = 0; ai < 2; ++ai)
 #pragma unroll
-                for (int m = 0; m < 4; ++m) { const int row = row0 + ai * 128 + m * 16;
-#pragma unroll
-                    for (int bj = 0; bj < 2; ++bj)
-#pragma unroll
-                        for (int n = 0; n < 2; ++n) { const f32x4 a = acc[ai][bj][m][n]; float* bp = bint + (size_t)(col0 + bj * 128 + n * 16 - C_BIN) * S + row;
-#pragma unroll
-                            for (int e = 0; e < 4; ++e) bp[(size_t)e * S] = a[e]; } }
-        } else {
-            int sh = 0; bf16_t* base;
-            if (kind == 1) { const int g = colt / 3072; sh = 2 * g; base = vta + (ptrdiff_t)(g * 1024 - g * 3072 - 2048) * (ptrdiff_t)S; }
-            else base = vtc - (ptrdiff_t)(C_CQKV + 2048) * (ptrdiff_t)S;
-#pragma unroll
-            for (int ai = 0; ai < 2; ++ai)
-#pragma unroll
-                for (int m = 0; m < 4; ++m) { const int row = row0 + ai * 128 + m * 16; const int prow = (kind == 3) ? ((row & ~12) | ((row & 4) << 1) | ((row & 8) >> 1)) : (((row & ((1 << sh) - 1)) * (S >> sh)) + (row >> sh));
-#pragma unroll
-                    for (int bj = 0; bj < 2; ++bj)
-#pragma unroll
-                        for (int n = 0; n < 2; ++n) { const f32x4 a = acc[ai][bj][m][n]; bf16_t* bp = base + (ptrdiff_t)(col0 + bj * 128 + n * 16) * (ptrdiff_t)S + prow;
-                            const unsigned p0 = pk2(a[0], a[1]), p1 = pk2(a[2], a[3]);
-                            bp[0] = (bf16_t)(p0 & 0xffff); bp[(size_t)S] = (bf16_t)(p0 >> 16); bp[(size_t)2 * S] = (bf16_t)(p1 & 0xffff); bp[(size_t)3 * S] = (bf16_t)(p1 >> 16); } }
+                for (int bj = 0; bj < 2; ++bj)
+#pragma unroll
+                    for (int m = 0; m < 4; ++m) {
+                        const int rowb = u.pm * 256 + ai * 128 + wr * 64 + m * 16;
+#pragma unroll
+                        for (int n = 0; n < 2; ++n)
+#pragma unroll
+                            for (int e = 0; e < 4; ++e) tl[(8 * fq + 4 * n + e) * 17 + fr] = acc[ai][bj][m][n][e];
+                        __builtin_amdgcn_wave_barrier();
+                        const LAS float* tc = tl + cl * 17;
+                        const int col = colg + bj * 128;
+                        if (kind == 2) {
+                            f32x4 o0 = {tc[8 * hs], tc[8 * hs + 1], tc[8 * hs + 2], tc[8 * hs + 3]}, o1 = {tc[8 * hs + 4], tc[8 * hs + 5], tc[8 * hs + 6], tc[8 * hs + 7]};
+                            float* bp = bint + (size_t)(col - C_BIN) * S + rowb + 8 * hs;
+                            *(f32x4*)bp = o0; *(f32x4*)(bp + 4) = o1;
+                        } else if (kind == 3) {
+                            u32x4 o = {pk2(tc[4 * hs], tc[4 * hs + 1]), pk2(tc[4 * hs + 2], tc[4 * hs + 3]), pk2(tc[8 + 4 * hs], tc[9 + 4 * hs]), pk2(tc[10 + 4 * hs], tc[11 + 4 * hs])};
+                            *(u32x4*)(vtc + (size_t)(col - (C_CQKV + 2048)) * S + rowb + 8 * hs) = o;
+                        } else if (colt < 3072) {
+                            u32x4 o = {pk2(tc[8 * hs], tc[8 * hs + 1]), pk2(tc[8 * hs + 2], tc[8 * hs + 3]), pk2(tc[8 * hs + 4], tc[8 * hs + 5]), pk2(tc[8 * hs + 6], tc[8 * hs + 7])};
+                            *(u32x4*)(vta + (size_t)(col - 2048) * S + rowb + 8 * hs) = o;
+                        } else {
+#pragma unroll
+                            for (int k = 0; k < 2; ++k) { const int res = 2 * hs + k;
+                                u32x2 o = {pk2(tc[res], tc[res + 4]), pk2(tc[res + 8], tc[res + 12])};
+                                *(u32x2*)(vta + (size_t)(1024 + col - 3072 - 2048) * S + res * (S >> 2) + (rowb >> 2)) = o; }
+                        }
+                        __builtin_amdgcn_wave_barrier();
+                    }
         }
     }
 };
@@ -220,43 +245,65 @@
     pg8::StaticOrder so;
     DI bool next(int i, pg8::Unit& u) const { pg8::Unit b; if (!so.next(i / 3, b)) return false; const int nb = i % 3; u.pm = b.pm + 32 * nb; u.pn = b.pn + 8 * nb; return true; }
 };
-struct EpiProj {
+struct EpiProj {   static constexpr bool PERM = false;
     const bf16_t* proj; const float* mb; float* yf; bf16_t* yb;
     DI void operator()(const f32x4 (&acc)[2][2][4][2], const pg8::Unit& u, int wr, int wc, int fr, int fq) const {
         const int nb = u.pm >> 5;
         const int row0 = (u.pm & 31) * 256 + wr * 64 + fr, col0 = (u.pn & 7) * 256 + wc * 32 + 4 * fq;
+        f32x4 b4[2][2];
+#pragma unroll
+        for (int bj = 0; bj < 2; ++bj)
+#pragma unroll
+            for (int n = 0; n < 2; ++n) b4[bj][n] = *(const f32x4*)(mb + nb * D + col0 + bj * 128 + n * 16);
 #pragma unroll
         for (int ai = 0; ai < 2; ++ai)
 #pragma unroll
-            for (int m = 0; m < 4; ++m) { const int row = row0 + ai * 128 + m * 16;
-#pragma unroll
-                for (int bj = 0; bj < 2; ++bj)
-#pragma unroll
-                    for (int n = 0; n < 2; ++n) { const int col = col0 + bj * 128 + n * 16; const f32x4 a = acc[ai][bj][m][n];
-                        const u32x2 mg = *(const u32x2*)(proj + (size_t)row * NIN + C_MERGE + nb * D + col);
-                        const f32x4 b4 = *(const f32x4*)(mb + nb * D + col);
-                        f32x4 v;
-                        v[0] = a[0] * sigm_f(bflo(mg[0]) + b4[0]); v[1] = a[1] * sigm_f(bfhi(mg[0]) + b4[1]);
-                        v[2] = a[2] * sigm_f(bflo(mg[1]) + b4[2]); v[3] = a[3] * sigm_f(bfhi(mg[1]) + b4[3]);
-                        float* yp = yf + (size_t)row * D + col;
-                        if (nb > 0) v += *(const f32x4*)yp;
-                        if (nb < 2) *(f32x4*)yp = v;
-                        else { u32x2 o = {pk2(v[0], v[1]), pk2(v[2], v[3])}; *(u32x2*)(yb + (size_t)row * D + col) = o; } } }
+            for (int mp = 0; mp < 2; ++mp) {
+                u32x2 mg[2][2][2]; f32x4 yv[2][2][2];
+#pragma unroll
+                for (int mi = 0; mi < 2; ++mi) { const int row = row0 + ai * 128 + (2 * mp + mi) * 16;
+#pragma unroll
+                    for (int bj = 0; bj < 2; ++bj)
+#pragma unroll
+                        for (int n = 0; n < 2; ++n) { const int col = col0 + bj * 128 + n * 16;
+                            mg[mi][bj][n] = *(const u32x2*)(proj + (size_t)row * NIN + C_MERGE + nb * D + col);
+                            if (nb > 0) yv[mi][bj][n] = *(const f32x4*)(yf + (size_t)row * D + col); else yv[mi][bj][n] = (f32x4){0.f, 0.f, 0.f, 0.f}; } }
+#pragma unroll
+                for (int mi = 0; mi < 2; ++mi) { const int m = 2 * mp + mi; const int row = row0 + ai * 128 + m * 16;
+#pragma unroll
+                    for (int bj = 0; bj < 2; ++bj)
+#pragma unroll
+                        for (int n = 0; n < 2; ++n) { const int col = col0 + bj * 128 + n * 16; const f32x4 a = acc[ai][bj][m][n]; const u32x2 g2 = mg[mi][bj][n]; const f32x4 bb = b4[bj][n];
+                            f32x4 v = yv[mi][bj][n];
+                            v[0] += a[0] * sigm_f(bflo(g2[0]) + bb[0]); v[1] += a[1] * sigm_f(bfhi(g2[0]) + bb[1]);
+                            v[2] += a[2] * sigm_f(bflo(g2[1]) + bb[2]); v[3] += a[3] * sigm_f(bfhi(g2[1]) + bb[3]);
+                            if (nb < 2) *(f32x4*)(yf + (size_t)row * D + col) = v;
+                            else { u32x2 o = {pk2(v[0], v[1]), pk2(v[2], v[3])}; *(u32x2*)(yb + (size_t)row * D + col) = o; } } }
+            }
     }
 };
-struct EpiOut {
+struct EpiOut {   static constexpr bool PERM = false;
     const float* xold; float* xnew;
     DI void operator()(const f32x4 (&acc)[2][2][4][2], const pg8::Unit& u, int wr, int wc, int fr, int fq) const {
         const int row0 = u.pm * 256 + wr * 64 + fr, col0 = u.pn * 256 + wc * 32 + 4 * fq;
 #pragma unroll
         for (int ai = 0; ai < 2; ++ai)
 #pragma unroll
-            for (int m = 0; m < 4; ++m) { const int row = row0 + ai * 128 + m * 16;
-#pragma unroll
-                for (int bj = 0; bj < 2; ++bj)
-#pragma unroll
-                    for (int n = 0; n < 2; ++n) { const size_t o = (size_t)row * D + col0 + bj * 128 + n * 16;
-                        *(f32x4*)(xnew + o) = *(const f32x4*)(xold + o) + acc[ai][bj][m][n]; } }
+            for (int mp = 0; mp < 2; ++mp) {
+                f32x4 xv[2][2][2];
+#pragma unroll
+                for (int mi = 0; mi < 2; ++mi)
+#pragma unroll
+                    for (int bj = 0; bj < 2; ++bj)
+#pragma unroll
+                        for (int n = 0; n < 2; ++n) xv[mi][bj][n] = *(const f32x4*)(xold + (size_t)(row0 + ai * 128 + (2 * mp + mi) * 16) * D + col0 + bj * 128 + n * 16);
+#pragma unroll
+                for (int mi = 0; mi < 2; ++mi)
+#pragma unroll
+                    for (int bj = 0; bj < 2; ++bj)
+#pragma unroll
+                        for (int n = 0; n < 2; ++n) *(f32x4*)(xnew + (size_t)(row0 + ai * 128 + (2 * mp + mi) * 16) * D + col0 + bj * 128 + n * 16) = xv[mi][bj][n] + acc[ai][bj][2 * mp + mi][n];
+            }
     }
 };
 DI float wave_sum(float v) {
@@ -342,6 +389,49 @@
     }
 }
 
+
+DI void split8(const f32x4 a, const f32x4 b, bf16x8& hi, bf16x8& lo) {
+    u32x4 h, l2;
+    h[0] = pk2(a[0], a[1]); h[1] = pk2(a[2], a[3]); h[2] = pk2(b[0], b[1]); h[3] = pk2(b[2], b[3]);
+    l2[0] = pk2(a[0] - bflo(h[0]), a[1] - bfhi(h[0])); l2[1] = pk2(a[2] - bflo(h[1]), a[3] - bfhi(h[1]));
+    l2[2] = pk2(b[0] - bflo(h[2]), b[1] - bfhi(h[2])); l2[3] = pk2(b[2] - bflo(h[3]), b[3] - bfhi(h[3]));
+    hi = __builtin_bit_cast(bf16x8, h); lo = __builtin_bit_cast(bf16x8, l2);
+}
+DI void phase_tgen(const Params& p) {
+    const int tid = tidx(), wave = tid >> 6, lane = tid & 63, r = lane & 31, hh = lane >> 5;
+    float* tt = (float*)(p.ws + WS_TT);
+    for (int it = blockIdx.x * NWAVES + wave; it < DEPTH * 128 * 4; it += gridDim.x * NWAVES) {
+        const int l = it >> 9, cb = (it >> 2) & 127, rc = it & 3;
+        const float* w3 = p.in[I_HYW3] + (size_t)l * 64 * 4096 + cb * 32 + r;
+        bf16x8 ahi[4], alo[4];
+#pragma unroll
+        for (int ks = 0; ks < 4; ++ks) {
+            f32x4 a, b;
+#pragma unroll
+            for (int j = 0; j < 4; ++j) { a[j] = w3[(size_t)(16 * ks + 8 * hh + j) * 4096]; b[j] = w3[(size_t)(16 * ks + 8 * hh + 4 + j) * 4096]; }
+            split8(a, b, ahi[ks], alo[ks]);
+        }
+        const float* hid2 = (const float*)(p.ws + WS_HID2) + (size_t)l * S * 64;
+#pragma unroll 1
+        for (int rb = 0; rb < 64; ++rb) {
+            const int i0 = rc * 2048 + rb * 32;
+            const float* hr = hid2 + (size_t)(i0 + r) * 64 + 8 * hh;
+            f32x16 acc;
+#pragma unroll
+            for (int i = 0; i < 16; ++i) acc[i] = 0.f;
+#pragma unroll
+            for (int ks = 0; ks < 4; ++ks) {
+                const f32x4 a = *(const f32x4*)(hr + 16 * ks), b = *(const f32x4*)(hr + 16 * ks + 4);
+                bf16x8 bhi, blo; split8(a, b, bhi, blo);
+                acc = MFMA32(ahi[ks], bhi, acc); acc = MFMA32(ahi[ks], blo, acc); acc = MFMA32(alo[ks], bhi, acc);
+            }
+            float* tp = tt + ((size_t)l * 4096 + cb * 32) * S + i0 + r;
+#pragma unroll
+            for (int reg = 0; reg < 16; ++reg) tp[(size_t)crow(reg, hh) * S] = acc[reg];
+        }
+    }
+}
+
 #define XI(i) ((i) + ((i) >> 4) + ((i) >> 8))
 DI cf cmul(cf a, cf b) { return (cf){a.x * b.x - a.y * b.y, a.x * b.y + a.y * b.x}; }
 DI cf twid(float frac) { return (cf){__builtin_amdgcn_cosf(frac), -__builtin_amdgcn_sinf(frac)}; }
@@ -364,10 +454,12 @@
 #pragma unroll 2
     for (int t = tid; t < 4096; t += NTHR) {
         const int j = t & (q - 1), base = (t >> (LOGM - 2)) * M + j;
-        cf a0 = X[XI(base)], a1 = X[XI(base + q)], a2 = X[XI(base + 2 * q)], a3 = X[XI(base + 3 * q)];
+        constexpr int QP = (q >= 256) ? (q + (q >> 4) + (q >> 8)) : ((q == 16) ? 17 : 1);
+        LAS cf* xp = X + XI(base);
+        cf a0 = xp[0], a1 = xp[QP], a2 = xp[2 * QP], a3 = xp[3 * QP];
         fwd4(a0, a1, a2, a3);
         const cf w1 = twid((float)j * (1.0f / M)), w2 = cmul(w1, w1), w3 = cmul(w2, w1);
-        X[XI(base)] = a0; X[XI(base + q)] = cmul(a1, w1); X[XI(base + 2 * q)] = cmul(a2, w2); X[XI(base + 3 * q)] = cmul(a3, w3);
+        xp[0] = a0; xp[QP] = cmul(a1, w1); xp[2 * QP] = cmul(a2, w2); xp[3 * QP] = cmul(a3, w3);
     }
 }
 template <int LOGM> DI void inv_r4_pass(LAS cf* X, int tid) {
@@ -377,9 +469,11 @@
     for (int t = tid; t < 4096; t += NTHR) {
         const int j = t & (q - 1), base = (t >> (LOGM - 2)) * M + j;
         const cf w1 = twidc((float)j * (1.0f / M)), w2 = cmul(w1, w1), w3 = cmul(w2, w1);
-        cf b0 = X[XI(base)], b1 = cmul(X[XI(base + q)], w1), b2 = cmul(X[XI(base + 2 * q)], w2), b3 = cmul(X[XI(base + 3 * q)], w3);
+        constexpr int QP = (q >= 256) ? (q + (q >> 4) + (q >> 8)) : ((q == 16) ? 17 : 1);
+        LAS cf* xp = X + XI(base);
+        cf b0 = xp[0], b1 = cmul(xp[QP], w1), b2 = cmul(xp[2 * QP], w2), b3 = cmul(xp[3 * QP], w3);
         inv4(b0, b1, b2, b3);
-        X[XI(base)] = b0; X[XI(base + q)] = b1; X[XI(base + 2 * q)] = b2; X[XI(base + 3 * q)] = b3;
+        xp[0] = b0; xp[QP] = b1; xp[2 * QP] = b2; xp[3 * QP] = b3;
     }
 }
 template <int LOGM> DI void fwd16(cf (&v)[16], int j) {
@@ -418,12 +512,14 @@
 #pragma unroll 1
     for (int t = tid; t < 1024; t += NTHR) {
         const int j = t & (q - 1), base = (t >> (LOGM - 4)) * M + j;
+        constexpr int QP = (q >= 256) ? (q + (q >> 4) + (q >> 8)) : ((q == 16) ? 17 : 1);
+        LAS cf* xp = X + XI(base);
         cf v[16];
 #pragma unroll
-        for (int n = 0; n < 16; ++n) v[n] = X[XI(base + n * q)];
+        for (int n = 0; n < 16; ++n) v[n] = xp[n * QP];
         fwd16<LOGM>(v, j);
 #pragma unroll
-        for (int n = 0; n < 16; ++n) X[XI(base + n * q)] = v[n];
+        for (int n = 0; n < 16; ++n) xp[n * QP] = v[n];
     }
 }
 template <int LOGM> DI void inv_r16_pass(LAS cf* X, int tid) {
@@ -432,12 +528,14 @@
 #pragma unroll 1
     for (int t = tid; t < 1024; t += NTHR) {
         const int j = t & (q - 1), base = (t >> (LOGM - 4)) * M + j;
+        constexpr int QP = (q >= 256) ? (q + (q >> 4) + (q >> 8)) : ((q == 16) ? 17 : 1);
+        LAS cf* xp = X + XI(base);
         cf v[16];
 #pragma unroll
-        for (int n = 0; n < 16; ++n) v[n] = X[XI(base + n * q)];
+        for (int n = 0; n < 16; ++n) v[n] = xp[n * QP];
         inv16<LOGM>(v, j);
 #pragma unroll
-        for (int n = 0; n < 16; ++n) X[XI(base + n * q)] = v[n];
+        for (int n = 0; n < 16; ++n) xp[n * QP] = v[n];
     }
 }
 DI int rev4(int pp) { const unsigned br = __brev((unsigned)pp) >> 18; return (int)(((br & 0x2AAAu) >> 1) | ((br & 0x1555u) << 1)); }
@@ -450,7 +548,7 @@
 constexpr int SPEC_STRIDE = 8208;
 DI void fft_conv(LAS cf* X, const f32x4* spec, int tid) {
     fft_forward(X, tid);
-#pragma unroll 2
+#pragma unroll 8
     for (int r = 0; r < 16; ++r) {
         const int k = tid + NTHR * r; const int pp = rev4(k);
         const f32x4 sp = spec[k]; const cf P = (cf){sp[0], sp[1]}, Mq = (cf){sp[2], sp[3]};
@@ -473,23 +571,16 @@
     int tid = tidx(); asm volatile("" : "+v"(tid));
     const int l = item >> 10, o = (item >> 9) & 1, pr = item & 511, a = 2 * pr;
     LAS cf* X = (LAS cf*)lds; LAS float* aux = (LAS float*)(lds + LDS_MAIN);
-    if (tid < 256) { const int j = tid >> 2, e = tid & 3; aux[tid] = p.in[I_HYW3][(size_t)(l * 64 + j) * 4096 + (o * 2 + (e >> 1)) * 1024 + a + (e & 1)]; }
-    __syncthreads();
     const float mind = -3.0701134573253943f, maxd = -15.350567286626972f;
     const float da = fabsf(mind + (float)a * ((maxd - mind) / 1023.0f)), db = fabsf(mind + (float)(a + 1) * ((maxd - mind) / 1023.0f));
-    const float* hid2 = (const float*)(p.ws + WS_HID2) + (size_t)l * S * 64;
     const float ska = p.in[I_HYSKIP][(l * 2 + o) * 1024 + a], skb = p.in[I_HYSKIP][(l * 2 + o) * 1024 + a + 1];
-#pragma unroll 1
-    for (int r = 0; r < 16; ++r) {
-        const int i = tid + NTHR * r;
-        const f32x4* hr = (const f32x4*)(hid2 + (size_t)i * 64);
-        float d0 = 0.f, d1 = 0.f, d2 = 0.f, d3 = 0.f;
-#pragma unroll
-        for (int jj = 0; jj < 16; ++jj) { const f32x4 hv = hr[jj];
-#pragma unroll
-            for (int e = 0; e < 4; ++e) { const f32x4 wv = *(const LAS f32x4*)(aux + (jj * 4 + e) * 4); d0 += hv[e] * wv[0]; d1 += hv[e] * wv[1]; d2 += hv[e] * wv[2]; d3 += hv[e] * wv[3]; } }
+    const float* tf = (const float*)(p.ws + WS_TT) + ((size_t)l * 4096 + (o * 2 + 0) * 1024 + a) * S;
+    const float* tb = (const float*)(p.ws + WS_TT) + ((size_t)l * 4096 + (o * 2 + 1) * 1024 + a) * S;
+#pragma unroll 16
+    for (int rr = 0; rr < 16; ++rr) {
+        const int i = tid + NTHR * rr;
         const float ti = (float)i / 8191.0f; const float ea = __expf(-ti * da), eb = __expf(-ti * db);
-        const float fa = d0 * ea, fb = d1 * eb, ba = d2 * ea, bb = d3 * eb;
+        const float fa = tf[i] * ea, fb = tf[S + i] * eb, ba = tb[i] * ea, bb = tb[S + i] * eb;
         if (i == 0) { X[XI(0)] = (cf){fa + ba + ska, fb + bb + skb}; X[XI(8192)] = (cf){0.f, 0.f}; }
         else { X[XI(i)] = (cf){fa, fb}; X[XI(16384 - i)] = (cf){ba, bb}; }
     }
@@ -525,20 +616,20 @@
 #pragma unroll
             for (int k = 0; k < 3; ++k) w[wh][c][k] = cw[k * 3072 + wh * 1024 + a + c];
     const f32x4* spec = (const f32x4*)(p.ws + WS_SPEC);
-#pragma unroll 2
+#pragma unroll 8
     for (int r = 0; r < 16; ++r) { const int t = tid + NTHR * r;
         X[XI(t)] = (cf){conv3(bint + (size_t)a * S, t, w[0][0][0], w[0][0][1], w[0][0][2]), conv3(bint + (size_t)(a + 1) * S, t, w[0][1][0], w[0][1][1], w[0][1][2])};
         X[XI(t + 8192)] = (cf){0.f, 0.f}; }
     __syncthreads();
     fft_conv(X, spec + (size_t)((l * 2 + 0) * 512 + pr) * SPEC_STRIDE, tid);
-#pragma unroll 2
+#pragma unroll 8
     for (int r = 0; r < 16; ++r) { const int t = tid + NTHR * r; const cf y = X[XI(t)];
         X[XI(t)] = (cf){y.x * conv3(bint + (size_t)(1024 + a) * S, t, w[1][0][0], w[1][0][1], w[1][0][2]), y.y * conv3(bint + (size_t)(1024 + a + 1) * S, t, w[1][1][0], w[1][1][1], w[1][1][2])};
         X[XI(t + 8192)] = (cf){0.f, 0.f}; }
     __syncthreads();
     fft_conv(X, spec + (size_t)((l * 2 + 1) * 512 + pr) * SPEC_STRIDE, tid);
     float* z2t = (float*)(p.ws + WS_Z2T);
-#pragma unroll 2
+#pragma unroll 8
     for (int r = 0; r < 16; ++r) { const int t = tid + NTHR * r; const cf y = X[XI(t)];
         z2t[(size_t)a * S + t] = y.x * conv3(bint + (size_t)(2048 + a) * S, t, w[2][0][0], w[2][0][1], w[2][0][2]);
         z2t[(size_t)(a + 1) * S + t] = y.y * conv3(bint + (size_t)(2048 + a + 1) * S, t, w[2][1][0], w[2][1][1], w[2][1][2]); }
@@ -827,10 +918,13 @@
 #ifndef REP_SPEC
 #define REP_SPEC 1
 #endif
+#ifndef REP_MISC
+#define REP_MISC 1
+#endif
 #ifndef REP_PROJ
 #define REP_PROJ 1
 #endif
-constexpr int NPH = 2 + 6 * DEPTH + 1;
+constexpr int NPH = 3 + 6 * DEPTH + 1;
 typedef const Params __attribute__((address_space(4)))* ParamsK;
 DI Params ldp(ParamsK pc) {
     asm volatile("" : "+s"(pc));
@@ -842,15 +936,16 @@
 }
 DI void run_phase(ParamsK pc, int ph, LAS unsigned char* lds) {
     if (ph == 0) { for (int rep = 0; rep < REP_PRO; ++rep) { const Params p = ldp(pc); phase_prologue(p, lds); __syncthreads(); } return; }
-    if (ph == 1) { for (int rep = 0; rep < REP_SPEC; ++rep) { const Params p = ldp(pc); for (int it = blockIdx.x; it < DEPTH * 2 * 512; it += gridDim.x) spectra_item(p, it, lds); } return; }
+    if (ph == 1) { const Params p = ldp(pc); phase_tgen(p); return; }
+    if (ph == 2) { for (int rep = 0; rep < REP_SPEC; ++rep) { const Params p = ldp(pc); for (int it = blockIdx.x; it < DEPTH * 2 * 512; it += gridDim.x) spectra_item(p, it, lds); } return; }
     if (ph == NPH - 1) { const Params p = ldp(pc); phase_rmsnorm((const float*)(p.ws + WS_X), p.in[I_FINALG], nullptr, p.out); return; }
-    const int l = (ph - 2) / 6, sp = (ph - 2) % 6;
-    if (sp == 0) { const Params p = ldp(pc); phase_rmsnorm((l == 0) ? p.in[I_X] : (const float*)(p.ws + WS_X), p.in[I_NORMG] + l * D, (bf16_t*)(p.ws + WS_H), nullptr); return; }
+    const int l = (ph - 3) / 6, sp = (ph - 3) % 6;
+    if (sp == 0) { for (int rep = 0; rep < REP_MISC; ++rep) { const Params p = ldp(pc); phase_rmsnorm((l == 0) ? p.in[I_X] : (const float*)(p.ws + WS_X), p.in[I_NORMG] + l * D, (bf16_t*)(p.ws + WS_H), nullptr); } return; }
     if (sp == 1) {
         const Params p = ldp(pc);
         pg8::Gemm g{(const bf16_t*)(p.ws + WS_H), (const bf16_t*)(p.ws + WS_WIN) + (size_t)l * NIN * D, S, NIN, D};
         pg8::StaticOrder so; so.init(S, NIN, gridDim.x, blockIdx.x);
-        EpiIn e{(bf16_t*)(p.ws + WS_PROJ), (bf16_t*)(p.ws + WS_VTA), (bf16_t*)(p.ws + WS_VTC), (float*)(p.ws + WS_BINT)};
+        EpiIn e{(bf16_t*)(p.ws + WS_PROJ), (bf16_t*)(p.ws + WS_VTA), (bf16_t*)(p.ws + WS_VTC), (float*)(p.ws + WS_BINT), lds + 131072};
 #pragma unroll 1
         for (int rep = 0; rep < REP_GEMMIN; ++rep) { pg8::gemm_phase(lds, g, so, e); __syncthreads(); }
         return;
@@ -866,7 +961,7 @@
         }
         return;
     }
-    if (sp == 3) { const Params p = ldp(pc); phase_post(p, lds); return; }
+    if (sp == 3) { for (int rep = 0; rep < REP_MISC; ++rep) { const Params p = ldp(pc); phase_post(p, lds); } return; }
     if (sp == 4) {
 #pragma unroll 1
         for (int rep = 0; rep < REP_PROJ; ++rep) {
@@ -884,7 +979,8 @@
         pg8::Gemm g{(const bf16_t*)(p.ws + WS_YB), (const bf16_t*)(p.ws + WS_WOUT) + (size_t)l * D * D, S, D, D};
         pg8::StaticOrder so; so.init(S, D, gridDim.x, blockIdx.x);
         EpiOut e{(l == 0) ? p.in[I_X] : (const float*)(p.ws + WS_X), (float*)(p.ws + WS_X)};
-        pg8::gemm_phase(lds, g, so, e);
+#pragma unroll 1
+        for (int rep = 0; rep < ((l == 0) ? REP_MISC : 1); ++rep) { pg8::gemm_phase(lds, g, so, e); __syncthreads(); }
     }
 }
 
```

Result: faster. 9.071 ms (-10.5%).
